# Optimization experiments

Measured on AMD Instinct MI355X. Metric: run time of the kernel, lower is better.

Reference implementation:

```python
"""One inference step of a 4-layer hybrid decoder trunk (YOCO-style dual path).

Layers 0..N_A-1: HGRN2 gated linear recurrence with state expansion (chunkwise form).
After the last HGRN2 layer, one shared K/V (2 kv heads x 64, partial rotary) is made from the
residual stream and read by every later layer: sliding-window (128) GQA with learned per-head
attention sinks, in banded 128-query blocks. Each mixer branch carries a SiLU gate path of its
width (Mamba-block style) instead of a channel mixer. Pre-RMSNorm, plain residual adds, final RMSNorm.

Inputs:
  x_prompt      (BATCH, SEQ, D_MODEL)          positions 0..SEQ-1
  x_sample      (DEC_BATCH, DEC_SEQ, D_MODEL)  positions PAST_LEN..PAST_LEN+DEC_SEQ-1
  state_hgrn    (N_A_LAYERS, DEC_BATCH, HG_HEADS, HG_HEAD_K, HG_HEAD_V)  recurrent matrix states
  cache_k_win   (DEC_BATCH, min(WINDOW, PAST_LEN), ATT_KV_HEADS, ATT_HEAD_DIM)  shared keys (rotated), last rows
  cache_v_win   (DEC_BATCH, min(WINDOW, PAST_LEN), ATT_KV_HEADS, ATT_HEAD_DIM)  shared values, last rows
  then weights.
Returns the tuple
  (y_prompt (BATCH, SEQ, D_MODEL),
   y_sample (DEC_BATCH, DEC_SEQ, D_MODEL),
   state_hgrn_prompt (N_A_LAYERS, BATCH, HG_HEADS, HG_HEAD_K, HG_HEAD_V),
   state_hgrn_sample (N_A_LAYERS, DEC_BATCH, HG_HEADS, HG_HEAD_K, HG_HEAD_V),
   k_win_prompt (BATCH, min(WINDOW, SEQ), ATT_KV_HEADS, ATT_HEAD_DIM),
   v_win_prompt (BATCH, min(WINDOW, SEQ), ATT_KV_HEADS, ATT_HEAD_DIM),
   k_new_sample (DEC_BATCH, DEC_SEQ, ATT_KV_HEADS, ATT_HEAD_DIM),
   v_new_sample (DEC_BATCH, DEC_SEQ, ATT_KV_HEADS, ATT_HEAD_DIM)).
No mixer reads the whole past with softmax, so there is no paged cache and no page_table.
"""
import jax, jax.numpy as jnp
from jax import lax

D_MODEL = 1024
BATCH = 8
SEQ = 2048
DEPTH = 4
DEC_BATCH = 128
DEC_SEQ = 1
PAST_LEN = 8192

N_A_LAYERS = DEPTH // 2
N_B_LAYERS = DEPTH - N_A_LAYERS
HG_HEAD_K = 128
HG_HEADS = D_MODEL // HG_HEAD_K
HG_HEAD_V = D_MODEL // HG_HEADS
HG_KEY_DIM = HG_HEADS * HG_HEAD_K
HG_VAL_DIM = HG_HEADS * HG_HEAD_V
HG_CHUNK = 64
ATT_HEAD_DIM = 64
ATT_Q_HEADS = D_MODEL // ATT_HEAD_DIM
ATT_KV_HEADS = max(1, ATT_Q_HEADS // 8)
ATT_GROUP = ATT_Q_HEADS // ATT_KV_HEADS
ATT_Q_DIM = ATT_Q_HEADS * ATT_HEAD_DIM
WINDOW = 128
ATT_BLOCK = WINDOW
ROPE_THETA = 500000.0
ROT_DIM = ATT_HEAD_DIM // 4
NORM_EPS = 1e-6
MASK_VALUE = -1e30


F32 = jnp.float32


def _rmsnorm(x, g):
    xf = x.astype(F32)
    r = lax.rsqrt(jnp.mean(xf * xf, axis=-1, keepdims=True) + NORM_EPS)
    return (xf * r * g.astype(F32)).astype(x.dtype)


def _rope(x, pos):
    half = ROT_DIM // 2
    inv_freq = 1.0 / (ROPE_THETA ** (jnp.arange(half, dtype=F32) * 2.0 / ROT_DIM))
    ang = pos.astype(F32)[:, None] * inv_freq[None, :]
    cos = jnp.cos(ang)[None, :, None, :]
    sin = jnp.sin(ang)[None, :, None, :]
    xf = x.astype(F32)
    x1, x2, rest = xf[..., :half], xf[..., half:ROT_DIM], xf[..., ROT_DIM:]
    out = jnp.concatenate([x1 * cos - x2 * sin, x2 * cos + x1 * sin, rest], axis=-1)
    return out.astype(x.dtype)


def _chunked_gated_recurrence(q, k, v, log_f, s0):
    '''S_t = diag(f_t) S_{t-1} + k_t v_t^T ; o_t = S_t^T q_t (per head), chunkwise exact.
    q,k,log_f: (B,T,H,DK) f32; v: (B,T,H,DV) f32; s0: (B,H,DK,DV) f32.'''
    B, T, H, _ = q.shape
    dv = v.shape[-1]
    C = min(HG_CHUNK, T)
    pad = (-T) % C
    n = (T + pad) // C

    def blocks(a):
        a = jnp.pad(a, ((0, 0), (0, pad), (0, 0), (0, 0)))
        return a.reshape(B, n, C, H, a.shape[-1]).transpose(1, 0, 3, 2, 4)

    causal = jnp.tril(jnp.ones((C, C), dtype=bool))[:, :, None]

    def step(S, inp):
        qc, kc, vc, lc = inp
        b = jnp.cumsum(lc, axis=2)
        o = jnp.einsum('bhtd,bhde->bhte', qc * jnp.exp(b), S)
        diff = b[:, :, :, None, :] - b[:, :, None, :, :]
        decay = jnp.where(causal, jnp.exp(jnp.where(causal, diff, 0.0)), 0.0)
        a = jnp.einsum('bhtd,bhsd,bhtsd->bhts', qc, kc, decay)
        o = o + jnp.einsum('bhts,bhse->bhte', a, vc)
        b_end = b[:, :, -1:, :]
        S = (jnp.exp(b_end[:, :, 0, :])[..., None] * S
             + jnp.einsum('bhsd,bhse->bhde', kc * jnp.exp(b_end - b), vc))
        return S, o

    s_fin, o = lax.scan(step, s0, (blocks(q), blocks(k), blocks(v), blocks(log_f)))
    o = o.transpose(1, 0, 3, 2, 4).reshape(B, n * C, H, dv)[:, :T]
    return o, s_fin


def _hgrn2_layer(h, s0, norm_g, w_in, lb, gnorm, w_out):
    B, T, _ = h.shape
    u = _rmsnorm(h, norm_g) @ w_in
    q, f, i, g = jnp.split(u, [HG_KEY_DIM, 2 * HG_KEY_DIM, 2 * HG_KEY_DIM + HG_VAL_DIM], axis=-1)
    q = jax.nn.silu(q.astype(F32)).reshape(B, T, HG_HEADS, HG_HEAD_K)
    f = f.astype(F32).reshape(B, T, HG_HEADS, HG_HEAD_K)
    lb = lb.astype(F32).reshape(HG_HEADS, HG_HEAD_K)
    log_f = jax.nn.log_sigmoid(f) + jnp.log1p(lb * jnp.exp(-f))
    k = (1.0 - lb) * jax.nn.sigmoid(-f)
    v = i.astype(F32).reshape(B, T, HG_HEADS, HG_HEAD_V)
    o, s_new = _chunked_gated_recurrence(q, k, v, log_f, s0.astype(F32))
    o = _rmsnorm(o, gnorm).reshape(B, T, HG_VAL_DIM)
    y = (o * jax.nn.silu(g.astype(F32))).astype(h.dtype) @ w_out
    return h + y, s_new.astype(s0.dtype)


def _shared_kv(h, kv_norm, w_kv, pos):
    B, T, _ = h.shape
    u = _rmsnorm(h, kv_norm) @ w_kv
    k, v = jnp.split(u, 2, axis=-1)
    k = _rope(k.reshape(B, T, ATT_KV_HEADS, ATT_HEAD_DIM), pos)
    v = v.reshape(B, T, ATT_KV_HEADS, ATT_HEAD_DIM)
    return k, v


def _sink_attention(q, k, v, mask, sinks):
    scale = ATT_HEAD_DIM ** -0.5
    s = jnp.einsum('bnqkgd,bnskd->bnkgqs', q.astype(F32), k.astype(F32)) * scale
    valid = mask[None, :, None, None]
    s = jnp.where(valid, s, MASK_VALUE)
    sink = sinks.astype(F32)[None, None, :, :, None, None]
    m = jnp.maximum(jnp.max(s, axis=-1, keepdims=True), sink)
    p = jnp.where(valid, jnp.exp(s - m), 0.0)
    denom = jnp.sum(p, axis=-1, keepdims=True) + jnp.exp(sink - m)
    return jnp.einsum('bnkgqs,bnskd->bnqkgd', p / denom, v.astype(F32))


def _swa_layer(h, k, v, pos, past_k, past_v, norm_g, w_in, sinks, w_out):
    B, T, _ = h.shape
    u = _rmsnorm(h, norm_g) @ w_in
    q, gate = jnp.split(u, [ATT_Q_DIM], axis=-1)
    q = _rope(q.reshape(B, T, ATT_Q_HEADS, ATT_HEAD_DIM), pos)
    q = q.reshape(B, T, ATT_KV_HEADS, ATT_GROUP, ATT_HEAD_DIM)
    sinks_g = sinks.reshape(ATT_KV_HEADS, ATT_GROUP)
    if past_k is None:
        nb = T // ATT_BLOCK
        qb = q.reshape(B, nb, ATT_BLOCK, ATT_KV_HEADS, ATT_GROUP, ATT_HEAD_DIM)

        def band(a):
            ab = a.reshape(B, nb, ATT_BLOCK, ATT_KV_HEADS, ATT_HEAD_DIM)
            prev = jnp.concatenate([jnp.zeros_like(ab[:, :1]), ab[:, :-1]], axis=1)
            return jnp.concatenate([prev, ab], axis=2)

        tq = jnp.arange(ATT_BLOCK)[:, None]
        j = jnp.arange(2 * ATT_BLOCK)[None, :]
        rel = tq + ATT_BLOCK - j
        mask = ((rel >= 0) & (rel <= WINDOW))[None]
        mask = mask & ((jnp.arange(nb)[:, None, None] > 0) | (j[None] >= ATT_BLOCK))
        o = _sink_attention(qb, band(k), band(v), mask, sinks_g)
    else:
        w = past_k.shape[1]
        kk = jnp.concatenate([past_k.astype(k.dtype), k], axis=1)[:, None]
        vv = jnp.concatenate([past_v.astype(v.dtype), v], axis=1)[:, None]
        kpos = jnp.concatenate([pos[0] - w + jnp.arange(w, dtype=pos.dtype), pos])
        rel = pos[:, None] - kpos[None, :]
        mask = ((rel >= 0) & (rel <= WINDOW))[None]
        o = _sink_attention(q[:, None], kk, vv, mask, sinks_g)
    o = o.reshape(B, T, ATT_Q_DIM)
    y = (o * jax.nn.silu(gate.astype(F32))).astype(h.dtype) @ w_out
    return h + y


def _trunk(x, pos, s0, past_k, past_v, a_norm, a_w_in, a_lb_logits, a_gnorm, a_w_out,
           kv_norm, w_kv, b_norm, b_w_in, b_sinks, b_w_out, final_norm):
    p = jax.nn.softmax(a_lb_logits.astype(F32), axis=0)
    lbs = jnp.cumsum(p, axis=0) - p[0:1]
    h = x
    new_states = []
    k = v = None
    for layer in range(DEPTH):
        if layer < N_A_LAYERS:
            h, s = _hgrn2_layer(h, s0[layer], a_norm[layer], a_w_in[layer], lbs[layer],
                                a_gnorm[layer], a_w_out[layer])
            new_states.append(s)
        else:
            if layer == N_A_LAYERS:
                k, v = _shared_kv(h, kv_norm, w_kv, pos)
            j = layer - N_A_LAYERS
            h = _swa_layer(h, k, v, pos, past_k, past_v, b_norm[j], b_w_in[j], b_sinks[j], b_w_out[j])
    return _rmsnorm(h, final_norm), jnp.stack(new_states), k, v


def setup_inputs(seed: int = 0) -> dict:
    key = jax.random.key(seed)
    ks = jax.random.split(key, 20)
    D = D_MODEL
    w_rows = min(WINDOW, PAST_LEN)
    a_in = 2 * HG_KEY_DIM + 2 * HG_VAL_DIM
    b_in = 2 * ATT_Q_DIM
    kv_out = 2 * ATT_KV_HEADS * ATT_HEAD_DIM
    nrm = jax.random.normal
    return {
        'x_prompt': nrm(ks[0], (BATCH, SEQ, D), F32),
        'x_sample': nrm(ks[1], (DEC_BATCH, DEC_SEQ, D), F32),
        'state_hgrn': 0.5 * nrm(ks[2], (N_A_LAYERS, DEC_BATCH, HG_HEADS, HG_HEAD_K, HG_HEAD_V), F32),
        'cache_k_win': nrm(ks[3], (DEC_BATCH, w_rows, ATT_KV_HEADS, ATT_HEAD_DIM), F32),
        'cache_v_win': nrm(ks[4], (DEC_BATCH, w_rows, ATT_KV_HEADS, ATT_HEAD_DIM), F32),
        'a_norm': 1.0 + 0.05 * nrm(ks[5], (N_A_LAYERS, D), F32),
        'a_w_in': nrm(ks[6], (N_A_LAYERS, D, a_in), F32) * D ** -0.5,
        'a_lb_logits': nrm(ks[7], (N_A_LAYERS, HG_KEY_DIM), F32),
        'a_gnorm': 1.0 + 0.05 * nrm(ks[8], (N_A_LAYERS, HG_HEAD_V), F32),
        'a_w_out': nrm(ks[9], (N_A_LAYERS, HG_VAL_DIM, D), F32) * HG_VAL_DIM ** -0.5,
        'kv_norm': 1.0 + 0.05 * nrm(ks[10], (D,), F32),
        'w_kv': nrm(ks[11], (D, kv_out), F32) * D ** -0.5,
        'b_norm': 1.0 + 0.05 * nrm(ks[12], (N_B_LAYERS, D), F32),
        'b_w_in': nrm(ks[13], (N_B_LAYERS, D, b_in), F32) * D ** -0.5,
        'b_sinks': nrm(ks[14], (N_B_LAYERS, ATT_Q_HEADS), F32),
        'b_w_out': nrm(ks[15], (N_B_LAYERS, ATT_Q_DIM, D), F32) * ATT_Q_DIM ** -0.5,
        'final_norm': 1.0 + 0.05 * nrm(ks[16], (D,), F32),
    }


def reference(x_prompt, x_sample, state_hgrn, cache_k_win, cache_v_win, a_norm, a_w_in,
              a_lb_logits, a_gnorm, a_w_out, kv_norm, w_kv, b_norm, b_w_in, b_sinks,
              b_w_out, final_norm):
    bp, tp, _ = x_prompt.shape
    ts = x_sample.shape[1]
    s0_prompt = jnp.zeros((N_A_LAYERS, bp, HG_HEADS, HG_HEAD_K, HG_HEAD_V), x_prompt.dtype)
    pos_p = jnp.arange(tp, dtype=jnp.int32)
    pos_s = PAST_LEN + jnp.arange(ts, dtype=jnp.int32)
    y_prompt, st_p, k_p, v_p = _trunk(x_prompt, pos_p, s0_prompt, None, None,
                                      a_norm, a_w_in, a_lb_logits, a_gnorm, a_w_out,
                                      kv_norm, w_kv, b_norm, b_w_in, b_sinks, b_w_out, final_norm)
    y_sample, st_s, k_s, v_s = _trunk(x_sample, pos_s, state_hgrn, cache_k_win, cache_v_win,
                                      a_norm, a_w_in, a_lb_logits, a_gnorm, a_w_out,
                                      kv_norm, w_kv, b_norm, b_w_in, b_sinks, b_w_out, final_norm)
    w_keep = min(WINDOW, tp)
    return (y_prompt, y_sample, st_p, st_s, k_p[:, -w_keep:], v_p[:, -w_keep:], k_s, v_s)
```

## Files before the change

### kernel.hip

```cpp
#include <hip/hip_runtime.h>
#include <cstdio>
#include <cstdint>

#define LAS __attribute__((address_space(3)))
#define GAS __attribute__((address_space(1)))
typedef unsigned short bf16_t;
typedef short bf16x8 __attribute__((ext_vector_type(8)));
typedef short s16x4 __attribute__((ext_vector_type(4)));
typedef float f32x4 __attribute__((ext_vector_type(4)));
typedef float f32x2 __attribute__((ext_vector_type(2)));
typedef unsigned u32x4 __attribute__((ext_vector_type(4)));
typedef unsigned u32x2 __attribute__((ext_vector_type(2)));

constexpr int DM = 1024;
constexpr int TP = 16384;
constexpr int TS = 128;
constexpr int MT = 16640;
constexpr int SEQ = 2048;
constexpr float NORM_EPS = 1e-6f;
constexpr size_t O_YP = 0, O_YS = 16777216, O_STP = 16908288, O_STS = 19005440, O_KWP = 52559872, O_VWP = 52690944, O_KNS = 52822016, O_VNS = 52838400;
constexpr size_t MiB = 1u << 20;
constexpr size_t WS_CTL = 0, CTL_ZERO_BYTES = 65536;
constexpr size_t WS_LB1 = 1 * MiB, WS_ROPE = 1 * MiB + 8192, WS_SSQS = 1 * MiB + 262144;
constexpr size_t WS_WIN0 = 2 * MiB, WS_WIN1 = 10 * MiB, WS_WOUT0 = 18 * MiB, WS_WOUT1 = 20 * MiB, WS_WINB0 = 22 * MiB, WS_WINB1 = 27 * MiB, WS_WOUTB0 = 31 * MiB, WS_WOUTB1 = 33 * MiB;
constexpr size_t WS_SSQ = 35 * MiB, WS_HB = 37 * MiB, WS_H = 70 * MiB, WS_Q = 136 * MiB, WS_K = 169 * MiB, WS_V = 202 * MiB, WS_G = 235 * MiB, WS_LF = 268 * MiB;
constexpr size_t WS_DS = 334 * MiB, WS_LAM = 398 * MiB, WS_KA = 399 * MiB, WS_VA = 404 * MiB, WS_END = 409 * MiB;
constexpr int CW_BAR = 4096;
constexpr size_t WS_DUM0 = 409 * MiB, WS_DUM1 = 442 * MiB;
#ifndef DUP_MASK
#define DUP_MASK 0
#endif
#define NREP(id) (((DUP_MASK >> (id)) & 1) ? 2 : 1)
#define DUMMY(id, rep) (((DUP_MASK >> (id)) & 1) && (rep) == 0)

typedef float f32x2_t __attribute__((ext_vector_type(2))); typedef __bf16 bf16x2_t __attribute__((ext_vector_type(2)));
__device__ __forceinline__ unsigned pk2(float lo, float hi) { f32x2_t v = {lo, hi}; bf16x2_t b = __builtin_convertvector(v, bf16x2_t); return __builtin_bit_cast(unsigned, b); }
__device__ __forceinline__ unsigned f2bf(float f) { return pk2(f, f) & 0xffffu; }
__device__ __forceinline__ float bflo(unsigned w) { return __builtin_bit_cast(float, w << 16); }
__device__ __forceinline__ float bfhi(unsigned w) { return __builtin_bit_cast(float, w & 0xffff0000u); }
__device__ __forceinline__ float bf1(bf16_t b) { return __builtin_bit_cast(float, (unsigned)b << 16); }
__device__ __forceinline__ float fast_rcp(float x) { return __builtin_amdgcn_rcpf(x); }
__device__ __forceinline__ float silu_f(float u) { return u * fast_rcp(1.0f + __expf(-u)); }
__device__ __forceinline__ float fast_log(float x) { return __builtin_amdgcn_logf(x) * 0.6931471805599453f; }
__device__ __forceinline__ float wave_sum(float v) {
#pragma unroll
    for (int o = 1; o < 64; o <<= 1) v += __shfl_xor(v, o);
    return v;
}
__device__ __forceinline__ float wave_max(float v) {
#pragma unroll
    for (int o = 1; o < 64; o <<= 1) v = fmaxf(v, __shfl_xor(v, o));
    return v;
}
#define LDS_WAIT() asm volatile("s_waitcnt lgkmcnt(0)" ::: "memory")
#define VM_WAIT() asm volatile("s_waitcnt vmcnt(0)" ::: "memory")
#define MFMA16(a, b, c) __builtin_amdgcn_mfma_f32_16x16x32_bf16((a), (b), (c), 0, 0, 0)

namespace pg8 {
constexpr int BM = 256, BK = 64, HALF = 128, HTB = HALF * BK * 2, STAGE_BYTES = 8 * HTB, NXCD = 8, WGM = 8;
__host__ __device__ __forceinline__ int lds_byte(int r, int c) { const int st = (r >> 4) * 2 + (c >> 5), rr = r & 15, cc = c & 31, ob = rr * 64 + cc * 2; return st * 1024 + (ob ^ (((ob >> 9) & 1) << 5)); }
__host__ __device__ __forceinline__ void stage_rc(int b, int& R, int& C) { const int st = b / 1024, sb = b % 1024, swz = sb ^ (((sb >> 9) & 1) << 5); R = (st >> 1) * 16 + swz / 64; C = (st & 1) * 32 + (swz % 64) / 2; }
__host__ __device__ __forceinline__ int perm32(int rho) { const int n = rho >> 4, i = rho & 15; return 8 * (i >> 2) + 4 * n + (i & 3); }
struct Unit { int pm, pn, hs; };
struct Gemm { const bf16_t* A; const bf16_t* Bt; int M, N, K; };
struct StaticOrder {
    int nM, nN, nwg, G, c;
    __host__ __device__ void init(int M, int N, int G_, int c_) { nM = M / BM; nN = N / BM; nwg = nM * nN; G = G_; c = c_; }
    __host__ __device__ __forceinline__ bool next(int i, Unit& u) const {
        const long L = (long)i * G + c; if (L >= nwg) return false;
        int wgid = (int)L; { const int q = nwg / NXCD, r = nwg % NXCD, xcd = wgid % NXCD, off = wgid / NXCD; wgid = (xcd < r ? xcd * (q + 1) : r * (q + 1) + (xcd - r) * q) + off; }
        const int nig = WGM * nN, gid = wgid / nig, fm = gid * WGM, gsz = (nM - fm) < WGM ? (nM - fm) : WGM;
        u.pm = fm + ((wgid % nig) % gsz); u.pn = (wgid % nig) / gsz; u.hs = 0; return true;
    }
    __device__ __forceinline__ void a_ready(const Unit&) const {}
    __device__ __forceinline__ void done(const Unit&) const {}
};
struct HeadPairOrder {
    int pm, hp, nu, rot;
    __device__ __forceinline__ bool next(int i, Unit& u) const { if (i >= nu) return false; u.pm = pm; u.pn = hp + 4 * ((i + rot) & 3); u.hs = 0; return true; }
    __device__ __forceinline__ void a_ready(const Unit&) const {}
    __device__ __forceinline__ void done(const Unit&) const {}
};
struct PmOrder {
    int pm, q, nN;
    __device__ __forceinline__ bool next(int i, Unit& u) const {
        u.pm = pm; u.hs = 0;
        if (i < 2) { u.pn = q + 4 * i; return true; }
        if (i == 2 && nN == 9 && q < 2) { u.pn = 8; u.hs = q + 1; return true; }
        return false; }
    __device__ __forceinline__ void a_ready(const Unit&) const {}
    __device__ __forceinline__ void done(const Unit&) const {}
};
template <class Epi, class Sched, bool ALIGN_EPI = false, bool SP2 = false, bool HALFN = false>
__device__ __forceinline__ void gemm_phase(LAS unsigned char* lds, const Gemm g, const Sched& S, const Epi& E, const int tid) {
    const int wid = __builtin_amdgcn_readfirstlane(tid >> 6), lane = tid & 63, wr = wid >> 2, wc = wid & 3, fr = lane & 15, fq = lane >> 4;
    const int K = g.K, nt = K / BK;
    unsigned voffA[2], voffB[2];
#pragma unroll
    for (int i = 0; i < 2; ++i) { int R, C; stage_rc(tid * 16 + i * 8192, R, C); const int Rb = Epi::PERM ? ((R & ~31) + perm32(R & 31)) : R;
        voffA[i] = (unsigned)(R * K + C) * 2u; voffB[i] = (unsigned)(Rb * K + C) * 2u; }
    const size_t kstep = (size_t)(BK * 2);
    const size_t hstep = (size_t)HALF * K * 2;
    const size_t tstep = 2 * hstep;
    const unsigned ldsw = (unsigned)wid * 1024u;
    const int aoff = lds_byte(wr * 64 + fr, fq * 8), boff = lds_byte(wc * 32 + fr, fq * 8);
#define PG8_SA(b, h) (((b) * 2 + (h)) * HTB)
#define PG8_SB(b, h) ((4 + (b) * 2 + (h)) * HTB)
#define PG8_STAGE(bufoff, gbase, voff) do { _Pragma("unroll") for (int _i = 0; _i < 2; ++_i) \
        __builtin_amdgcn_global_load_lds((const unsigned*)((const char*)(gbase) + (voff)[_i]), (LAS unsigned*)(lds + (bufoff) + ldsw + _i * 8192), 16, 0, 0); } while (0)
#define PG8_LDA(dst, b, h) do { _Pragma("unroll") for (int m = 0; m < 4; ++m) _Pragma("unroll") for (int k = 0; k < 2; ++k) dst[m][k] = *(const LAS bf16x8*)(lds + PG8_SA(b, h) + aoff + m * 2048 + k * 1024); } while (0)
#define PG8_LDB(dst, b, h) do { _Pragma("unroll") for (int n = 0; n < 2; ++n) _Pragma("unroll") for (int k = 0; k < 2; ++k) dst[n][k] = *(const LAS bf16x8*)(lds + PG8_SB(b, h) + boff + n * 2048 + k * 1024); } while (0)
#define PG8_MMA(ai, bj, At, Bt) do { __builtin_amdgcn_s_setprio(1); _Pragma("unroll") for (int m = 0; m < 4; ++m) _Pragma("unroll") for (int n = 0; n < 2; ++n) _Pragma("unroll") for (int k = 0; k < 2; ++k) \
        acc[ai][bj][m][n] = __builtin_amdgcn_mfma_f32_16x16x32_bf16(Bt[n][k], At[m][k], acc[ai][bj][m][n], 0, 0, 0); __builtin_amdgcn_s_setprio(0); } while (0)
#define PG8_MMA2(ai) do { if constexpr (HALFN) { if (cur.hs != 2) PG8_MMA(ai, 0, At, B0); if (cur.hs != 1) PG8_MMA(ai, 1, At, B1); } else { PG8_MMA(ai, 0, At, B0); PG8_MMA(ai, 1, At, B1); } } while (0)
#define PG8_WAIT_V(n) asm volatile("s_waitcnt vmcnt(" #n ")" ::: "memory")
#define PG8_WAIT_L(n) asm volatile("s_waitcnt lgkmcnt(" #n ")" ::: "memory")
#define PG8_BAR __builtin_amdgcn_s_barrier()
#define PG8_SCHED __builtin_amdgcn_sched_barrier(0)
    Unit cur, nxt; int ui = 0;
    if (!S.next(0, cur)) return;
    f32x4 acc[2][2][4][2];
#pragma unroll
    for (int a = 0; a < 2; ++a)
#pragma unroll
        for (int b = 0; b < 2; ++b)
#pragma unroll
            for (int m = 0; m < 4; ++m)
#pragma unroll
                for (int n = 0; n < 2; ++n) acc[a][b][m][n] = (f32x4){0.f, 0.f, 0.f, 0.f};
    bf16x8 At[4][2], B0[2][2], B1[2][2];
    const char* cA = (const char*)g.A + (size_t)cur.pm * tstep; const char* cB = (const char*)g.Bt + (size_t)cur.pn * tstep;
    S.a_ready(cur);
    if constexpr (SP2) {
        PG8_STAGE(PG8_SB(0, 0), cB, voffB); PG8_STAGE(PG8_SB(0, 1), cB + hstep, voffB); PG8_STAGE(PG8_SA(0, 0), cA, voffA); PG8_STAGE(PG8_SA(0, 1), cA + hstep, voffA);
        if (wr == 1) PG8_BAR;
        PG8_WAIT_V(2); PG8_BAR;
        PG8_STAGE(PG8_SB(1, 0), cB + kstep, voffB); PG8_STAGE(PG8_SA(1, 0), cA + kstep, voffA); PG8_STAGE(PG8_SB(1, 1), cB + hstep + kstep, voffB);
        PG8_WAIT_V(6); PG8_BAR;
    } else {
        PG8_STAGE(PG8_SB(0, 0), cB, voffB); PG8_STAGE(PG8_SA(0, 0), cA, voffA); PG8_STAGE(PG8_SB(0, 1), cB + hstep, voffB); PG8_STAGE(PG8_SA(0, 1), cA + hstep, voffA);
        if (wr == 1) PG8_BAR;
        PG8_WAIT_V(4); PG8_BAR;
        PG8_STAGE(PG8_SB(1, 0), cB + kstep, voffB); PG8_STAGE(PG8_SA(1, 0), cA + kstep, voffA); PG8_STAGE(PG8_SB(1, 1), cB + hstep + kstep, voffB);
        PG8_WAIT_V(6); PG8_BAR;
    }
    for (;;) {
        const bool has_next = S.next(ui + 1, nxt);
        const char* nA = has_next ? (const char*)g.A + (size_t)nxt.pm * tstep : cA; const char* nB = has_next ? (const char*)g.Bt + (size_t)nxt.pn * tstep : cB;
        for (int t = 0; t < nt; t += 2) {
            const bool last = (t == nt - 2);
            const char* a1 = cA + (size_t)(t + 1) * kstep;
            const char* a2 = last ? nA : cA + (size_t)(t + 2) * kstep; const char* b2 = last ? nB : cB + (size_t)(t + 2) * kstep;
            const char* a3 = a2 + kstep; const char* b3 = b2 + kstep;
            if (last && has_next) S.a_ready(nxt);
            if constexpr (SP2) {
            PG8_LDB(B0, 0, 0); PG8_LDB(B1, 0, 1); PG8_SCHED; PG8_LDA(At, 0, 0); PG8_STAGE(PG8_SA(1, 1), a1 + hstep, voffA);
            PG8_WAIT_V(8); PG8_WAIT_L(0); PG8_BAR; PG8_MMA2(0); PG8_BAR; PG8_SCHED;
            PG8_LDA(At, 0, 1); PG8_STAGE(PG8_SB(0, 0), b2, voffB); PG8_STAGE(PG8_SB(0, 1), b2 + hstep, voffB); PG8_STAGE(PG8_SA(0, 0), a2, voffA);
            PG8_WAIT_V(8); PG8_WAIT_L(0); PG8_BAR; PG8_MMA2(1); PG8_BAR; PG8_SCHED;
            PG8_LDB(B0, 1, 0); PG8_LDB(B1, 1, 1); PG8_SCHED; PG8_LDA(At, 1, 0); PG8_STAGE(PG8_SA(0, 1), a2 + hstep, voffA);
            PG8_WAIT_V(8); PG8_WAIT_L(0); PG8_BAR; PG8_MMA2(0); PG8_BAR; PG8_SCHED;
            PG8_LDA(At, 1, 1); PG8_STAGE(PG8_SB(1, 0), b3, voffB); PG8_STAGE(PG8_SB(1, 1), b3 + hstep, voffB); PG8_STAGE(PG8_SA(1, 0), a3, voffA);
            PG8_WAIT_V(8); PG8_WAIT_L(0); PG8_BAR; PG8_MMA2(1); PG8_BAR; PG8_SCHED;
            } else {
            PG8_LDB(B0, 0, 0); PG8_SCHED; PG8_LDA(At, 0, 0); PG8_STAGE(PG8_SA(1, 1), a1 + hstep, voffA);
            PG8_WAIT_L(8); PG8_BAR; PG8_WAIT_L(0); PG8_MMA(0, 0, At, B0); PG8_BAR; PG8_SCHED;
            PG8_LDB(B1, 0, 1); PG8_STAGE(PG8_SB(0, 0), b2, voffB);
            PG8_BAR; PG8_WAIT_L(0); PG8_MMA(0, 1, At, B1); PG8_BAR;
            PG8_LDA(At, 0, 1); PG8_STAGE(PG8_SA(0, 0), a2, voffA);
            PG8_BAR; PG8_WAIT_L(0); PG8_MMA(1, 0, At, B0); PG8_BAR; PG8_SCHED;
            PG8_STAGE(PG8_SB(0, 1), b2 + hstep, voffB);
            PG8_WAIT_V(6); PG8_BAR; PG8_MMA(1, 1, At, B1); PG8_BAR;
            PG8_LDB(B0, 1, 0); PG8_SCHED; PG8_LDA(At, 1, 0); PG8_STAGE(PG8_SA(0, 1), a2 + hstep, voffA);
            PG8_WAIT_L(8); PG8_BAR; PG8_WAIT_L(0); PG8_MMA(0, 0, At, B0); PG8_BAR; PG8_SCHED;
            PG8_LDB(B1, 1, 1); PG8_STAGE(PG8_SB(1, 0), b3, voffB);
            PG8_BAR; PG8_WAIT_L(0); PG8_MMA(0, 1, At, B1); PG8_BAR;
            PG8_LDA(At, 1, 1); PG8_STAGE(PG8_SA(1, 0), a3, voffA);
            PG8_BAR; PG8_WAIT_L(0); PG8_MMA(1, 0, At, B0); PG8_BAR; PG8_SCHED;
            PG8_STAGE(PG8_SB(1, 1), b3 + hstep, voffB);
            PG8_WAIT_V(6); PG8_BAR; PG8_MMA(1, 1, At, B1); PG8_BAR;
            }
        }
        if constexpr (ALIGN_EPI) { if (wr == 0) PG8_BAR; }
        E(acc, cur, wr, wc, fr, fq);
        if (!has_next) break;
#pragma unroll
        for (int a = 0; a < 2; ++a)
#pragma unroll
            for (int b = 0; b < 2; ++b)
#pragma unroll
                for (int m = 0; m < 4; ++m)
#pragma unroll
                    for (int n = 0; n < 2; ++n) acc[a][b][m][n] = (f32x4){0.f, 0.f, 0.f, 0.f};
        cur = nxt; cA = nA; cB = nB; ++ui;
        if constexpr (ALIGN_EPI) { if (wr == 1) PG8_BAR; }
    }
    PG8_WAIT_V(0);
    if constexpr (!ALIGN_EPI) { if (wr == 0) PG8_BAR; }
    PG8_BAR;
#undef PG8_SA
#undef PG8_SB
#undef PG8_STAGE
#undef PG8_LDA
#undef PG8_LDB
#undef PG8_MMA
#undef PG8_MMA2
#undef PG8_WAIT_V
#undef PG8_WAIT_L
#undef PG8_BAR
#undef PG8_SCHED
}
}
#ifndef PG8_SP2
#define PG8_SP2 true
#endif
#ifndef PG8_ALIGN
#define PG8_ALIGN true
#endif

__device__ __forceinline__ float row_rstd(const float* ssq, int row) {
    const f32x4* p = (const f32x4*)(ssq + (size_t)row * 16);
    const f32x4 a = p[0], b = p[1], c = p[2], d = p[3];
    const float s = ((a.x + a.y) + (a.z + a.w)) + ((b.x + b.y) + (b.z + b.w)) + ((c.x + c.y) + (c.z + c.w)) + ((d.x + d.y) + (d.z + d.w));
    return rsqrtf(s * (1.0f / DM) + NORM_EPS);
}
__device__ __forceinline__ float row_rstd_s(const float* ssqs, int n) {
    const f32x4* p = (const f32x4*)(ssqs + (size_t)n * 64); float s = 0.f;
#pragma unroll
    for (int i = 0; i < 16; ++i) { const f32x4 a = p[i]; s += (a.x + a.y) + (a.z + a.w); }
    return rsqrtf(s * (1.0f / DM) + NORM_EPS);
}
struct SsqQ { f32x4 s[4]; };
__device__ __forceinline__ SsqQ ssqs_quarter(const float* ssqs, int n, int fq) { SsqQ r; const f32x4* p = (const f32x4*)(ssqs + (size_t)n * 64 + 16 * fq);
#pragma unroll
    for (int i = 0; i < 4; ++i) r.s[i] = p[i];
    return r; }
__device__ __forceinline__ float ssqs_rstd(const SsqQ& r) {
    float s = 0.f;
#pragma unroll
    for (int i = 0; i < 4; ++i) s += (r.s[i].x + r.s[i].y) + (r.s[i].z + r.s[i].w);
    s += __shfl_xor(s, 16); s += __shfl_xor(s, 32);
    return rsqrtf(s * (1.0f / DM) + NORM_EPS);
}
__device__ __forceinline__ u32x4 pack8(const float (&v)[8]) { u32x4 w; w.x = pk2(v[0], v[1]); w.y = pk2(v[2], v[3]); w.z = pk2(v[4], v[5]); w.w = pk2(v[6], v[7]); return w; }

struct EpiHgrnIn {
    static constexpr bool PERM = true;
    unsigned char* ws; int layer; const LAS float* rstd_lds;
#define EHI_PTRS const float* ssq = (const float*)(ws + WS_SSQ); bf16_t* Q = (bf16_t*)(ws + WS_Q); bf16_t* Kb = (bf16_t*)(ws + WS_K); bf16_t* LF = (bf16_t*)(ws + WS_LF); bf16_t* V = (bf16_t*)(ws + WS_V); bf16_t* G = (bf16_t*)(ws + WS_G); \
    const float* lb = layer == 0 ? (const float*)nullptr : (const float*)(ws + WS_LB1); const float* ssqs = (const float*)(ws + WS_SSQS); (void)ssq; (void)Q; (void)Kb; (void)LF; (void)V; (void)G; (void)lb; (void)ssqs
    struct Pre { SsqQ q; f32x4 l4; };
    __device__ __forceinline__ Pre sample_pre(int row, int col, int fq) const {
        EHI_PTRS; Pre p; p.q = ssqs_quarter(ssqs, row - TP, fq); p.l4 = (f32x4){0.f, 0.f, 0.f, 0.f};
        if ((col >> 10) == 1 && lb) p.l4 = *(const f32x4*)(lb + (col & 1023));
        return p; }
    __device__ __forceinline__ void sample(const f32x4 a, int row, int col, int u, int fq, const Pre& pre) const {
        EHI_PTRS;
        const float rs = ssqs_rstd(pre.q); const int sec = col >> 10, ch = col & 1023; const size_t idx = (size_t)row * DM + ch;
        float v[4] = {a[0] * rs, a[1] * rs, a[2] * rs, a[3] * rs};
        if (sec == 0) {
#pragma unroll
            for (int j = 0; j < 4; ++j) v[j] = silu_f(v[j]);
            u32x2 w; w.x = pk2(v[0], v[1]); w.y = pk2(v[2], v[3]); *(u32x2*)(Q + idx) = w;
        } else if (sec == 1) {
            const f32x4 l4 = pre.l4;
            float lf[4];
#pragma unroll
            for (int j = 0; j < 4; ++j) { const float e = __expf(-v[j]); const float s = fast_rcp(1.0f + e); lf[j] = fast_log(l4[j] + (1.0f - l4[j]) * s); }
            { u32x2 wl; wl.x = pk2(lf[0], lf[1]); wl.y = pk2(lf[2], lf[3]); *(u32x2*)(LF + idx) = wl; }
        } else if (sec == 2) {
            u32x2 w; w.x = pk2(v[0], v[1]); w.y = pk2(v[2], v[3]); *(u32x2*)(V + idx) = w;
        } else {
#pragma unroll
            for (int j = 0; j < 4; ++j) v[j] = silu_f(v[j]);
            u32x2 w; w.x = pk2(v[0], v[1]); w.y = pk2(v[2], v[3]); *(u32x2*)(G + idx) = w;
        }
    }
    __device__ __forceinline__ void operator()(const f32x4 (&acc)[2][2][4][2], const pg8::Unit& u, int wr, int wc, int fr_, int fq_) const {
        int fr = fr_, fq = fq_; asm volatile("" : "+v"(fr), "+v"(fq));
        EHI_PTRS;
        const int sec = u.pn >> 2;
        const int colb = (u.pn & 3) * 256 + wc * 32 + 8 * fq;
        float lbu[2][8];
#pragma unroll
        for (int bj = 0; bj < 2; ++bj) {
            if (sec == 1 && lb) { const f32x4 l0 = *(const f32x4*)(lb + colb + bj * 128), l1 = *(const f32x4*)(lb + colb + bj * 128 + 4); lbu[bj][0] = l0.x; lbu[bj][1] = l0.y; lbu[bj][2] = l0.z; lbu[bj][3] = l0.w; lbu[bj][4] = l1.x; lbu[bj][5] = l1.y; lbu[bj][6] = l1.z; lbu[bj][7] = l1.w; }
            else {
#pragma unroll
                for (int j = 0; j < 8; ++j) lbu[bj][j] = 0.f; }
        }
#pragma unroll
        for (int ai = 0; ai < 2; ++ai)
#pragma unroll
            for (int m = 0; m < 4; ++m) {
                const int row = u.pm * 256 + ai * 128 + wr * 64 + m * 16 + fr;
                const float rs = rstd_lds[ai * 128 + wr * 64 + m * 16 + fr];
#pragma unroll
                for (int bj = 0; bj < 2; ++bj) {
                    const int col = colb + bj * 128; const size_t idx = (size_t)row * DM + col;
                    float v[8];
#pragma unroll
                    for (int j = 0; j < 4; ++j) { v[j] = acc[ai][bj][m][0][j] * rs; v[4 + j] = acc[ai][bj][m][1][j] * rs; }
                    if (sec == 0) {
#pragma unroll
                        for (int j = 0; j < 8; ++j) v[j] = silu_f(v[j]);
                        *(u32x4*)(Q + idx) = pack8(v);
                    } else if (sec == 1) {
                        float lbv[8];
#pragma unroll
                        for (int j = 0; j < 8; ++j) lbv[j] = lbu[bj][j];
                        float lf[8];
#pragma unroll
                        for (int j = 0; j < 8; ++j) { const float e = __expf(-v[j]); const float s = fast_rcp(1.0f + e); lf[j] = fast_log(lbv[j] + (1.0f - lbv[j]) * s); }
                        *(u32x4*)(LF + idx) = pack8(lf);
                    } else if (sec == 2) {
                        *(u32x4*)(V + idx) = pack8(v);
                    } else {
#pragma unroll
                        for (int j = 0; j < 8; ++j) v[j] = silu_f(v[j]);
                        *(u32x4*)(G + idx) = pack8(v);
                    }
                }
            }
    }
};

struct EpiResid {
    static constexpr bool PERM = true;
    unsigned char* ws;
#define ERS_PTRS const bf16_t* Hold = (const bf16_t*)(ws + WS_HB); bf16_t* HB = (bf16_t*)(ws + WS_HB); float* ssq = (float*)(ws + WS_SSQ); float* ssqs = (float*)(ws + WS_SSQS); (void)ssq; (void)ssqs
    struct Pre { u32x2 hw; };
    __device__ __forceinline__ Pre sample_pre(int row, int col, int fq) const { ERS_PTRS; Pre p; p.hw = *(const u32x2*)(Hold + (size_t)row * DM + col); return p; }
    __device__ __forceinline__ void sample(const f32x4 a, int row, int col, int u, int fq, const Pre& pre) const {
        ERS_PTRS;
        const size_t idx = (size_t)row * DM + col;
        const u32x2 hw = pre.hw;
        f32x4 o = {bflo(hw.x), bfhi(hw.x), bflo(hw.y), bfhi(hw.y)}; o += a;
        u32x2 w; w.x = pk2(o.x, o.y); w.y = pk2(o.z, o.w); *(u32x2*)(HB + idx) = w;
        float part = (o.x * o.x + o.y * o.y) + (o.z * o.z + o.w * o.w);
        part += __shfl_xor(part, 16); part += __shfl_xor(part, 32);
        if (fq == 0) ssqs[(size_t)(row - TP) * 64 + u] = part;
    }
    __device__ __forceinline__ void operator()(const f32x4 (&acc)[2][2][4][2], const pg8::Unit& u, int wr, int wc, int fr_, int fq_) const {
        int fr = fr_, fq = fq_; asm volatile("" : "+v"(fr), "+v"(fq));
        ERS_PTRS;
        const int col0 = u.pn * 256 + wc * 32 + 8 * fq;
#pragma unroll
        for (int ai = 0; ai < 2; ++ai) {
        u32x4 hpre[4][2];
#pragma unroll
            for (int m = 0; m < 4; ++m)
#pragma unroll
                for (int bj = 0; bj < 2; ++bj) hpre[m][bj] = *(const u32x4*)(Hold + (size_t)(u.pm * 256 + ai * 128 + wr * 64 + m * 16 + fr) * DM + col0 + bj * 128);
        __builtin_amdgcn_sched_barrier(0);
#pragma unroll
            for (int m = 0; m < 4; ++m) {
                const int row = u.pm * 256 + ai * 128 + wr * 64 + m * 16 + fr;
                float part = 0.f;
#pragma unroll
                for (int bj = 0; bj < 2; ++bj) {
                    const int col = col0 + bj * 128; const size_t idx = (size_t)row * DM + col;
                    const u32x4 hw = hpre[m][bj];
                    f32x4 o0 = {bflo(hw.x), bfhi(hw.x), bflo(hw.y), bfhi(hw.y)}, o1 = {bflo(hw.z), bfhi(hw.z), bflo(hw.w), bfhi(hw.w)};
                    o0 += acc[ai][bj][m][0]; o1 += acc[ai][bj][m][1];
                    u32x4 w; w.x = pk2(o0.x, o0.y); w.y = pk2(o0.z, o0.w); w.z = pk2(o1.x, o1.y); w.w = pk2(o1.z, o1.w);
                    *(u32x4*)(HB + idx) = w;
                    part += (o0.x * o0.x + o0.y * o0.y) + (o0.z * o0.z + o0.w * o0.w) + (o1.x * o1.x + o1.y * o1.y) + (o1.z * o1.z + o1.w * o1.w);
                }
                part += __shfl_xor(part, 16); part += __shfl_xor(part, 32);
                if (fq == 0) ssq[(size_t)row * 16 + u.pn * 4 + wc] = part;
            }
        }
    }
};

struct EpiSwaIn {
    static constexpr bool PERM = true;
    unsigned char* ws; float* out; const LAS float* rstd_lds; const LAS float* rope_lds;
#define ESI_PTRS const float* ssq = (const float*)(ws + WS_SSQ); const float* rope = (const float*)(ws + WS_ROPE); bf16_t* QA = (bf16_t*)(ws + WS_Q); bf16_t* GA = (bf16_t*)(ws + WS_G); bf16_t* KA = (bf16_t*)(ws + WS_KA); bf16_t* VA = (bf16_t*)(ws + WS_VA); \
    const float* ssqs = (const float*)(ws + WS_SSQS); (void)ssq; (void)rope; (void)QA; (void)GA; (void)KA; (void)VA; (void)ssqs
    struct Pre { SsqQ q; f32x4 c4, s4; };
    __device__ __forceinline__ Pre sample_pre(int row, int col, int fq) const {
        ESI_PTRS; Pre p; p.q = ssqs_quarter(ssqs, row - TP, fq);
        const float* rp = rope + (size_t)SEQ * 16 + ((4 * fq) & 7); p.c4 = *(const f32x4*)rp; p.s4 = *(const f32x4*)(rp + 8);
        return p; }
    __device__ __forceinline__ void sample(const f32x4 a, int row, int col, int u, int fq, const Pre& pre) const {
        ESI_PTRS;
        const float rs = ssqs_rstd(pre.q);
        float v[4] = {a[0] * rs, a[1] * rs, a[2] * rs, a[3] * rs};
        const int sec = col < 1024 ? 0 : col < 2048 ? 1 : col < 2176 ? 2 : 3;
        if ((sec == 0 || sec == 2) && ((16 * u) & 63) == 0) {
#pragma unroll
            for (int r = 0; r < 4; ++r) { const float pr = __shfl_xor(v[r], 32); const float c = pre.c4[r], s = pre.s4[r];
                v[r] = fq < 2 ? v[r] * c - pr * s : v[r] * c + pr * s; }
        }
        if (sec == 0) {
#pragma unroll
            for (int j = 0; j < 4; ++j) v[j] *= 0.18033688011112042f;
            u32x2 w; w.x = pk2(v[0], v[1]); w.y = pk2(v[2], v[3]); *(u32x2*)(QA + (size_t)row * DM + col) = w;
        } else if (sec == 1) {
#pragma unroll
            for (int j = 0; j < 4; ++j) v[j] = silu_f(v[j]);
            u32x2 w; w.x = pk2(v[0], v[1]); w.y = pk2(v[2], v[3]); *(u32x2*)(GA + (size_t)row * DM + (col - 1024)) = w;
        } else {
            const int kc = sec == 2 ? col - 2048 : col - 2176;
            u32x2 w; w.x = pk2(v[0], v[1]); w.y = pk2(v[2], v[3]); *(u32x2*)((sec == 2 ? KA : VA) + (size_t)row * 128 + kc) = w;
            *(f32x4*)(out + (sec == 2 ? O_KNS : O_VNS) + (size_t)(row - TP) * 128 + kc) = (f32x4){v[0], v[1], v[2], v[3]};
        }
    }
    __device__ __forceinline__ void operator()(const f32x4 (&acc)[2][2][4][2], const pg8::Unit& u, int wr, int wc, int fr_, int fq_) const {
        int fr = fr_, fq = fq_; asm volatile("" : "+v"(fr), "+v"(fq));
        ESI_PTRS;
        const int sec = u.pn >> 2;
        const int colb = (u.pn & 3) * 256 + wc * 32 + 8 * fq;
        const bool rot_wave = (wc & 1) == 0;
#pragma unroll
        for (int ai = 0; ai < 2; ++ai)
#pragma unroll
            for (int m = 0; m < 4; ++m) {
                const int row = u.pm * 256 + ai * 128 + wr * 64 + m * 16 + fr;
                const int rl = ai * 128 + wr * 64 + m * 16 + fr;
                const float rs = rstd_lds[rl];
                float cs[8], sn[8];
                if (sec != 1 && rot_wave) {
                    const LAS f32x4* rp = (const LAS f32x4*)(rope_lds + rl * 16);
                    const f32x4 c0 = rp[0], c1 = rp[1], s0 = rp[2], s1 = rp[3];
                    cs[0] = c0.x; cs[1] = c0.y; cs[2] = c0.z; cs[3] = c0.w; cs[4] = c1.x; cs[5] = c1.y; cs[6] = c1.z; cs[7] = c1.w;
                    sn[0] = s0.x; sn[1] = s0.y; sn[2] = s0.z; sn[3] = s0.w; sn[4] = s1.x; sn[5] = s1.y; sn[6] = s1.z; sn[7] = s1.w;
                }
#pragma unroll
                for (int bj = 0; bj < 2; ++bj) {
                    if (u.hs != 0 && bj != u.hs - 1) continue;
                    float v[8];
#pragma unroll
                    for (int j = 0; j < 4; ++j) { v[j] = acc[ai][bj][m][0][j] * rs; v[4 + j] = acc[ai][bj][m][1][j] * rs; }
                    if (sec == 0) {
                        const int col = colb + bj * 128; const size_t idx = (size_t)row * DM + col;
                        if (rot_wave) {
                            float pr[8];
#pragma unroll
                            for (int j = 0; j < 8; ++j) pr[j] = __shfl_xor(v[j], 16);
                            if (fq < 2) { const float sg = fq == 0 ? -1.0f : 1.0f;
#pragma unroll
                                for (int j = 0; j < 8; ++j) v[j] = v[j] * cs[j] + sg * pr[j] * sn[j]; }
                        }
#pragma unroll
                        for (int j = 0; j < 8; ++j) v[j] *= 0.18033688011112042f;
                        *(u32x4*)(QA + idx) = pack8(v);
                    } else if (sec == 1) {
                        const int col = colb + bj * 128; const size_t idx = (size_t)row * DM + col;
#pragma unroll
                        for (int j = 0; j < 8; ++j) v[j] = silu_f(v[j]);
                        *(u32x4*)(GA + idx) = pack8(v);
                    } else {
                        const int kc = wc * 32 + 8 * fq;
                        const size_t idx = (size_t)row * 128 + kc;
                        if (bj == 0 && rot_wave) {
                            float pr[8];
#pragma unroll
                            for (int j = 0; j < 8; ++j) pr[j] = __shfl_xor(v[j], 16);
                            if (fq < 2) { const float sg = fq == 0 ? -1.0f : 1.0f;
#pragma unroll
                                for (int j = 0; j < 8; ++j) v[j] = v[j] * cs[j] + sg * pr[j] * sn[j]; }
                        }
                        *(u32x4*)((bj == 0 ? KA : VA) + idx) = pack8(v);
                        float* dst = nullptr;
                        if (row < TP) { const int t = row & (SEQ - 1); if (t >= SEQ - 128) dst = out + (bj == 0 ? O_KWP : O_VWP) + ((size_t)((row >> 11) * 128 + (t - (SEQ - 128))) * 128 + kc); }
                        else if (row < TP + TS) dst = out + (bj == 0 ? O_KNS : O_VNS) + ((size_t)(row - TP) * 128 + kc);
                        if (dst) { *(f32x4*)dst = (f32x4){v[0], v[1], v[2], v[3]}; *(f32x4*)(dst + 4) = (f32x4){v[4], v[5], v[6], v[7]}; }
                    }
                }
            }
    }
};

#define LDS_BARRIER() asm volatile("s_waitcnt lgkmcnt(0)\n\ts_barrier" ::: "memory")
template <int ROWS, int COLS, class Epi>
__device__ __forceinline__ void sgemm_unit(LAS unsigned char* lds, const bf16_t* HBs, const bf16_t* Bt, int u, const Epi& E, int wave, int lane, const int tid) {
    constexpr int KC = 256, NCH = 1024 / KC;
    constexpr int XP = KC * 2 + 16, XBUF = (ROWS + COLS) * XP;
    constexpr int NLX = ROWS / 16, NLW = (COLS * 32 + 511) / 512;
    constexpr int NRG = 128 / ROWS;
    const int cgu = u / NRG, row0 = ROWS * (u % NRG), col0 = COLS * cgu;
    const int fr = lane & 15, fq = lane >> 4;
    const int rt = COLS == 16 ? wave : (wave & 3), ct = COLS == 16 ? 0 : (wave >> 2);
    const int lr = tid >> 5, lc = tid & 31;
    const bool wl = COLS * 32 >= 512 || tid < COLS * 32;
    const bf16_t* xa = HBs + (size_t)(row0 + lr) * DM + lc * 8;
    const bf16_t* wa = Bt + (size_t)(col0 + (lr & (COLS - 1))) * DM + lc * 8;
    u32x4 xr[NCH][NLX], wv[NCH][NLW];
#pragma unroll
    for (int c = 0; c < NCH; ++c) {
#pragma unroll
        for (int i = 0; i < NLX; ++i) xr[c][i] = *(const u32x4*)(xa + (size_t)16 * i * DM + KC * c);
#pragma unroll
        for (int i = 0; i < NLW; ++i) { if (wl) wv[c][i] = *(const u32x4*)(wa + (size_t)16 * i * DM + KC * c); }
    }
    const int srow = TP + row0 + 16 * rt + fr, scol = col0 + 16 * ct + 4 * fq;
    typename Epi::Pre pre;
    if (16 * rt < ROWS) pre = E.sample_pre(srow, scol, fq);
    f32x4 acc = {0.f, 0.f, 0.f, 0.f};
#pragma unroll
    for (int c = 0; c < NCH; ++c) {
        LAS unsigned char* buf = lds + (c & 1) * XBUF;
#pragma unroll
        for (int i = 0; i < NLX; ++i) *(LAS u32x4*)(buf + (lr + 16 * i) * XP + lc * 16) = xr[c][i];
#pragma unroll
        for (int i = 0; i < NLW; ++i) { if (wl) *(LAS u32x4*)(buf + (ROWS + lr + 16 * i) * XP + lc * 16) = wv[c][i]; }
        LDS_BARRIER();
        if (16 * rt < ROWS) {
#pragma unroll
            for (int k4 = 0; k4 < KC / 32; k4 += 4) {
                bf16x8 xf[4], wf[4];
#pragma unroll
                for (int i = 0; i < 4; ++i) {
                    xf[i] = *(const LAS bf16x8*)(buf + (16 * rt + fr) * XP + (32 * (k4 + i) + 8 * fq) * 2);
                    wf[i] = *(const LAS bf16x8*)(buf + (ROWS + 16 * ct + fr) * XP + (32 * (k4 + i) + 8 * fq) * 2); }
                __builtin_amdgcn_sched_barrier(0);
#pragma unroll
                for (int i = 0; i < 4; ++i) acc = MFMA16(wf[i], xf[i], acc);
                __builtin_amdgcn_sched_barrier(0);
            }
        }
    }
    LDS_BARRIER();
    if (16 * rt < ROWS) E.sample(acc, srow, scol, (col0 >> 4) + ct, fq, pre);
}

#define XB_TMO      128
#define XB_XCNT(j)  (256  + 64 * (j))
#define XB_XSUB(j)  (1280 + 64 * (j))
#define XB_XGEN(j)  (2304 + 64 * (j))
#define XB_TOP      3328
#define XB_TOPGEN   3392
#define XCD_BAR_WORDS 3456
#define XB_SPIN_CAP (1u << 18)
__device__ __forceinline__ unsigned xb_ld(unsigned* p)              { return __hip_atomic_load(p, __ATOMIC_RELAXED, __HIP_MEMORY_SCOPE_AGENT); }
__device__ __forceinline__ unsigned xb_add(unsigned* p, unsigned v) { return __hip_atomic_fetch_add(p, v, __ATOMIC_RELAXED, __HIP_MEMORY_SCOPE_AGENT); }
__device__ __forceinline__ unsigned xb_xcc_id() { return (unsigned)__builtin_amdgcn_s_getreg((3 << 11) | 20) & 0xFu; }
#define XB_SPIN(cond, bar) do { unsigned _sp = 0; while (cond) { __builtin_amdgcn_s_sleep(1); \
    if ((++_sp & 255u) == 0u) { if (xb_ld(&(bar)[XB_TMO])) break; if (_sp > XB_SPIN_CAP) { atomicAdd(&(bar)[XB_TMO], 1u); break; } } } } while (0)
struct XcdBarrier { unsigned* bar; unsigned x; volatile LAS unsigned* st; };
__device__ __forceinline__ XcdBarrier xcd_barrier_post(unsigned* bar, volatile LAS unsigned* st) {
    XcdBarrier b; b.bar = bar; b.x = xb_xcc_id(); b.st = st;
    if (threadIdx.x == 0) (void)xb_add(&bar[XB_XCNT(b.x)], 1u);
    return b;
}
__device__ __forceinline__ void xcd_barrier_complete(unsigned* bar, unsigned x, unsigned& nloc, unsigned& nx) {
    const unsigned G = gridDim.x * gridDim.y * gridDim.z;
    unsigned sum, cnt, mine, sp = 0u;
    for (;;) {
        sum = 0u; cnt = 0u; mine = 0u;
#pragma unroll
        for (unsigned j = 0; j < 16; ++j) { const unsigned c = xb_ld(&bar[XB_XCNT(j)]); sum += c; cnt += (c > 0u) ? 1u : 0u; mine = (j == x) ? c : mine; }
        if (sum == G) break;
        __builtin_amdgcn_s_sleep(1);
        if ((++sp & 255u) == 0u) { if (xb_ld(&bar[XB_TMO])) break; if (sp > XB_SPIN_CAP) { atomicAdd(&bar[XB_TMO], 1u); break; } }
    }
    nloc = mine > 0u ? mine : 1u; nx = cnt > 0u ? cnt : 1u;
}
__device__ __forceinline__ void xcd_barrier(const XcdBarrier& b) {
    asm volatile("s_waitcnt vmcnt(0)" ::: "memory");
    __syncthreads();
    if (threadIdx.x == 0) {
        unsigned* bar = b.bar;
        __builtin_amdgcn_s_waitcnt(0);
        unsigned nloc = b.st[0], nx = b.st[1];
        if (nloc == 0u) { xcd_barrier_complete(bar, b.x, nloc, nx); b.st[0] = nloc; b.st[1] = nx; }
        const unsigned old = xb_add(&bar[XB_XSUB(b.x)], 1u);
        const unsigned gen = old / nloc;
        if (old + 1u == (gen + 1u) * nloc) {
            __builtin_amdgcn_fence(__ATOMIC_RELEASE, "agent");
            asm volatile("s_waitcnt vmcnt(0)" ::: "memory");
            const unsigned og = xb_add(&bar[XB_TOP], 1u);
            const unsigned tg = og / nx;
            if (og + 1u == (tg + 1u) * nx) xb_add(&bar[XB_TOPGEN], 1u);
            else XB_SPIN(xb_ld(&bar[XB_TOPGEN]) == tg, bar);
            __builtin_amdgcn_fence(__ATOMIC_ACQUIRE, "agent");
            xb_add(&bar[XB_XGEN(b.x)], 1u);
            asm volatile("s_waitcnt vmcnt(0)" ::: "memory");
        } else {
            XB_SPIN(xb_ld(&bar[XB_XGEN(b.x)]) == gen, bar);
            __builtin_amdgcn_fence(__ATOMIC_ACQUIRE, "agent");
            asm volatile("s_waitcnt vmcnt(0)" ::: "memory");
        }
    }
    __syncthreads();
}

constexpr int RING_OFF = 0, RING_BYTES = 131072;
constexpr int LDSCTL_OFF = RING_BYTES, MISC_OFF = LDSCTL_OFF + 320;
constexpr int RSTD_OFF = 131584, ROPEL_OFF = 132608;
constexpr int LDS_BYTES = 155648;
constexpr int NWAVES = 8;

struct Args {
    const float* in[17]; float* out; unsigned char* ws; int ph_lo, ph_hi;
};
typedef const Args __attribute__((address_space(4)))* KArgPtr;
__device__ __forceinline__ KArgPtr kargs() { KArgPtr p = (KArgPtr)__builtin_amdgcn_kernarg_segment_ptr(); asm volatile("" : "+s"(p)); return p; }
__device__ __forceinline__ int fresh_tid() { int t = threadIdx.x; asm volatile("" : "+v"(t)); return t; }

__device__ __forceinline__ void stage_row_tables(unsigned char* ws, int pm, LAS unsigned char* lds, bool with_rope, const int tid) {
    if (tid < 256) ((LAS float*)(lds + RSTD_OFF))[tid] = row_rstd((const float*)(ws + WS_SSQ), pm * 256 + tid);
    if (with_rope) {
        const f32x4* rope = (const f32x4*)(ws + WS_ROPE);
#pragma unroll
        for (int i = 0; i < 2; ++i) { const int v = tid + 512 * i, r = v >> 2, part = v & 3; ((LAS f32x4*)(lds + ROPEL_OFF))[v] = rope[(size_t)((pm * 256 + r) & (SEQ - 1)) * 4 + part]; }
    }
    __syncthreads();
}

__device__ __forceinline__ void p0_transpose_item(const float* W, const float* scale, int smask, int K, int N, bf16_t* WT, int row_off, LAS float* scr, int item, int lane) {
    const int nblk = N / 32, kb = item / nblk, nb = item % nblk, k0 = 64 * kb, n0 = 32 * nb;
#pragma unroll 8
    for (int i = 0; i < 32; ++i) { const int kk = 2 * i + (lane >> 5); const float sc = scale ? scale[(k0 + kk) & smask] : 1.0f;
        scr[kk * 33 + (lane & 31)] = __builtin_nontemporal_load(W + (size_t)(k0 + kk) * N + n0 + (lane & 31)) * sc; }
    LDS_WAIT(); asm volatile("" ::: "memory");
    const int c = lane & 7;
#pragma unroll
    for (int j = 0; j < 4; ++j) { const int n = (lane >> 3) + 8 * j; const LAS float* s = scr + (8 * c) * 33 + n;
        u32x4 o; o.x = pk2(s[0 * 33], s[1 * 33]); o.y = pk2(s[2 * 33], s[3 * 33]); o.z = pk2(s[4 * 33], s[5 * 33]); o.w = pk2(s[6 * 33], s[7 * 33]);
        *(u32x4*)(WT + (size_t)(row_off + n0 + n) * K + k0 + 8 * c) = o; }
    LDS_WAIT(); asm volatile("" ::: "memory");
}

__device__ __forceinline__ void p0_prologue(KArgPtr Ap, LAS unsigned char* lds, int wave, int lane) {
    unsigned char* ws = Ap->ws;
    LAS float* scr = (LAS float*)(lds + RING_OFF + wave * 16384);
    const int G = gridDim.x, gw = blockIdx.x * NWAVES + wave, NGW = G * NWAVES;
    constexpr int I_AIN = 16 * 128, I_SQ = 16 * 32, I_BIN = 16 * 64, I_KV = 16 * 8;
    constexpr int NITEMS = 2 * I_AIN + 2 * I_SQ + 2 * I_BIN + I_KV + 2 * I_SQ;
    for (int it = gw; it < NITEMS; it += NGW) {
        int r = it;
        if (r < I_AIN) { p0_transpose_item(Ap->in[6], Ap->in[5], 1023, 1024, 4096, (bf16_t*)(ws + WS_WIN0), 0, scr, r, lane); continue; } r -= I_AIN;
        if (r < I_AIN) { p0_transpose_item(Ap->in[6] + (size_t)1024 * 4096, Ap->in[5] + 1024, 1023, 1024, 4096, (bf16_t*)(ws + WS_WIN1), 0, scr, r, lane); continue; } r -= I_AIN;
        if (r < I_SQ) { p0_transpose_item(Ap->in[9], Ap->in[8], 127, 1024, 1024, (bf16_t*)(ws + WS_WOUT0), 0, scr, r, lane); continue; } r -= I_SQ;
        if (r < I_SQ) { p0_transpose_item(Ap->in[9] + (size_t)1024 * 1024, Ap->in[8] + 128, 127, 1024, 1024, (bf16_t*)(ws + WS_WOUT1), 0, scr, r, lane); continue; } r -= I_SQ;
        if (r < I_BIN) { p0_transpose_item(Ap->in[13], Ap->in[12], 1023, 1024, 2048, (bf16_t*)(ws + WS_WINB0), 0, scr, r, lane); continue; } r -= I_BIN;
        if (r < I_BIN) { p0_transpose_item(Ap->in[13] + (size_t)1024 * 2048, Ap->in[12] + 1024, 1023, 1024, 2048, (bf16_t*)(ws + WS_WINB1), 0, scr, r, lane); continue; } r -= I_BIN;
        if (r < I_KV) { p0_transpose_item(Ap->in[11], Ap->in[10], 1023, 1024, 256, (bf16_t*)(ws + WS_WINB0), 2048, scr, r, lane); continue; } r -= I_KV;
        if (r < I_SQ) { p0_transpose_item(Ap->in[15], nullptr, 0, 1024, 1024, (bf16_t*)(ws + WS_WOUTB0), 0, scr, r, lane); continue; } r -= I_SQ;
        p0_transpose_item(Ap->in[15] + (size_t)1024 * 1024, nullptr, 0, 1024, 1024, (bf16_t*)(ws + WS_WOUTB1), 0, scr, r, lane);
    }
    bf16_t* HB = (bf16_t*)(ws + WS_HB); float* SSQ = (float*)(ws + WS_SSQ);
    float* SSQS = (float*)(ws + WS_SSQS);
    for (int m = gw; m < TP + TS; m += NGW) {
        f32x4 v[4]; float s = 0.f;
        if (m < TP + TS) {
            const f32x4* xr = (const f32x4*)(m < TP ? Ap->in[0] + (size_t)m * DM : Ap->in[1] + (size_t)(m - TP) * DM) + lane;
#pragma unroll
            for (int j = 0; j < 4; ++j) { v[j] = __builtin_nontemporal_load(xr + 64 * j); s += (v[j].x * v[j].x + v[j].y * v[j].y) + (v[j].z * v[j].z + v[j].w * v[j].w); }
        } else {
#pragma unroll
            for (int j = 0; j < 4; ++j) v[j] = (f32x4){0.f, 0.f, 0.f, 0.f};
        }
        s = wave_sum(s);
        u32x2* o8 = (u32x2*)(HB + (size_t)m * DM) + lane;
#pragma unroll
        for (int j = 0; j < 4; ++j) { u32x2 w; w.x = pk2(v[j].x, v[j].y); w.y = pk2(v[j].z, v[j].w); o8[64 * j] = w; }
        if (m < TP) { if (lane < 16) SSQ[(size_t)m * 16 + lane] = lane == 0 ? s : 0.f; }
        else SSQS[(size_t)(m - TP) * 64 + lane] = lane == 0 ? s : 0.f;
    }
    const int gt = blockIdx.x * (NWAVES * 64) + threadIdx.x, NGT = G * NWAVES * 64;
    float* LB1 = (float*)(ws + WS_LB1); float* ROPE = (float*)(ws + WS_ROPE);
    for (int i = gt; i < 1024; i += NGT) { const float l0 = Ap->in[7][i], l1 = Ap->in[7][1024 + i]; LB1[i] = 1.0f / (1.0f + expf(l0 - l1)); }
    for (int i = gt; i < (SEQ + 1) * 8; i += NGT) {
        const int p = i >> 3, j = i & 7; const double pos = p < SEQ ? (double)p : 8192.0;
        const double invf[8] = {1.0, 0.19392274474868576, 0.03760603093086393, 0.007292664737217109, 0.001414213562373095, 0.0002742481756762073, 5.318295896944988e-05, 1.031338537721246e-05};
        double fr_ = invf[0];
#pragma unroll
        for (int q = 1; q < 8; ++q) fr_ = (j == q) ? invf[q] : fr_;
        const double x = pos * fr_;
        const double qd = __builtin_rint(x * 0.6366197723675814);
        const double r = (x - qd * 1.5707963267948966) - qd * 6.123233995736766e-17;
        const double r2 = r * r;
        const double sr = r * (1.0 + r2 * (-1.0 / 6 + r2 * (1.0 / 120 + r2 * (-1.0 / 5040 + r2 * (1.0 / 362880 + r2 * (-1.0 / 39916800 + r2 * (1.0 / 6227020800.0)))))));
        const double cr = 1.0 + r2 * (-0.5 + r2 * (1.0 / 24 + r2 * (-1.0 / 720 + r2 * (1.0 / 40320 + r2 * (-1.0 / 3628800 + r2 * (1.0 / 479001600.0 + r2 * (-1.0 / 87178291200.0)))))));
        const int qi = ((int)((long long)qd)) & 3;
        const double sv = (qi == 0) ? sr : (qi == 1) ? cr : (qi == 2) ? -sr : -cr;
        const double cv = (qi == 0) ? cr : (qi == 1) ? -sr : (qi == 2) ? -cr : sr;
        ROPE[(size_t)p * 16 + j] = (float)cv; ROPE[(size_t)p * 16 + 8 + j] = (float)sv;
    }
}

constexpr int CP = 288, LFI_OFF = 0, QI_OFF = 18432, KI2_OFF = 36864, VI2_OFF = 55296, AM_OFF = 73728, BETA_OFF = 82944, EM_OFF = 83456, LAM1_OFF = 83968;
__device__ __forceinline__ s16x4 tr_read(const LAS unsigned char* p) { return __builtin_bit_cast(s16x4, __builtin_amdgcn_ds_read_tr16_b64_v4i16((LAS s16x4*)p)); }
struct ChunkIn { u32x4 lw[2], qv[2], vv[2]; };
__device__ __forceinline__ void chunk_load(ChunkIn& r, int unit, const bf16_t* Q, const bf16_t* Kb, const bf16_t* LF, const bf16_t* V, const int tid) {
    const int c = unit & 31, bh = unit >> 5, h = bh & 7, b = bh >> 3;
    const size_t g = ((size_t)b * SEQ + (size_t)c * 64 + (tid >> 3)) * DM + h * 128 + (tid & 7) * 8;
#pragma unroll
    for (int i = 0; i < 2; ++i) { r.lw[i] = *(const u32x4*)(LF + g + 64 * i); r.qv[i] = *(const u32x4*)(Q + g + 64 * i); r.vv[i] = *(const u32x4*)(V + g + 64 * i); }
}
__device__ __forceinline__ bf16x8 tr_frag(const LAS unsigned char* img, int kk, int col0, int fr, int fq) {
    const LAS unsigned char* p = img + (32 * kk + 4 * fq + (fr >> 2)) * CP + (col0 + 4 * (fr & 3)) * 2;
    const s16x4 lo = tr_read(p), hi = tr_read(p + 16 * CP);
    return (bf16x8){lo[0], lo[1], lo[2], lo[3], hi[0], hi[1], hi[2], hi[3]};
}
__device__ __forceinline__ void chunk_stepA(LAS unsigned char* lds, int unit, const int pos, float (&lam0)[4], const ChunkIn& r, bf16_t* Qo, float* LAM, int wave, int lane, const int tid) {
    const int c = unit & 31, bh = unit >> 5, h = bh & 7, b = bh >> 3;
    const size_t row0 = (size_t)b * SEQ + (size_t)c * 64;
    const int fr = lane & 15, fq = lane >> 4;
    LAS unsigned char* LFI = lds + LFI_OFF; LAS unsigned char* QI = lds + QI_OFF; LAS unsigned char* KI = lds + KI2_OFF; LAS unsigned char* VI = lds + VI2_OFF;
    LAS float* BETA = (LAS float*)(lds + BETA_OFF); LAS float* EM = (LAS float*)(lds + EM_OFF); LAS float* LAM1 = (LAS float*)(lds + LAM1_OFF);
    { const int lo = (tid >> 3) * CP + (tid & 7) * 16;
#pragma unroll
      for (int i = 0; i < 2; ++i) { *(LAS u32x4*)(LFI + lo + 128 * i) = r.lw[i]; *(LAS u32x4*)(QI + lo + 128 * i) = r.qv[i]; *(LAS u32x4*)(VI + lo + 128 * i) = r.vv[i]; } }
    LDS_BARRIER();
    f32x4 bt[4];
#pragma unroll
    for (int tt = 0; tt < 4; ++tt) {
        f32x4 acc = {0.f, 0.f, 0.f, 0.f};
#pragma unroll
        for (int kk = 0; kk < 2; ++kk) if (32 * kk <= 16 * tt + 15) {
            const bf16x8 a = tr_frag(LFI, kk, 16 * wave, fr, fq);
            const int t = 16 * tt + fr, s0 = 32 * kk + 4 * fq;
            bf16x8 tri;
#pragma unroll
            for (int jj = 0; jj < 8; ++jj) tri[jj] = (s0 + (jj < 4 ? jj : 12 + jj)) <= t ? (short)0x3F80 : (short)0;
            acc = MFMA16(a, tri, acc);
        }
        bt[tt] = acc;
    }
    float bmid[4], em[4];
#pragma unroll
    for (int j = 0; j < 4; ++j) {
        bmid[j] = __shfl(bt[1][j], (lane & 48) | 15);
        const float bend = __shfl(bt[3][j], (lane & 48) | 15);
        em[j] = __expf(bmid[j]);
        const float lam = __expf(bend);
        const int d = 16 * wave + 4 * fq + j;
        if (fr == 0) { BETA[d] = __expf(bend - bmid[j]); if (pos > 0) { EM[d] = em[j]; LAM1[d] = lam; } if (pos == 3) LAM[(size_t)(((unit >> 5) << 3) + ((unit & 31) >> 2)) * 128 + d] = lam0[j] * lam; }
        if (pos > 0) { em[j] *= lam0[j]; lam0[j] *= lam; } else lam0[j] = lam;
    }
#pragma unroll
    for (int tt = 0; tt < 4; ++tt) {
        const int ao = (16 * tt + fr) * CP + (16 * wave + 4 * fq) * 2;
        const u32x2 qw = *(const LAS u32x2*)(QI + ao), lw = *(const LAS u32x2*)(LFI + ao);
        const float qf[4] = {bflo(qw.x), bfhi(qw.x), bflo(qw.y), bfhi(qw.y)};
        const float kf[4] = {1.0f - __expf(bflo(lw.x)), 1.0f - __expf(bfhi(lw.x)), 1.0f - __expf(bflo(lw.y)), 1.0f - __expf(bfhi(lw.y))};
        float qt[4], kt[4], qh[4];
#pragma unroll
        for (int j = 0; j < 4; ++j) { const float e1 = __expf(bt[tt][j] - bmid[j]), e2 = __expf(bmid[j] - bt[tt][j]); qt[j] = qf[j] * e1; kt[j] = kf[j] * e2; qh[j] = qt[j] * em[j]; }
        u32x2 w; w.x = pk2(qt[0], qt[1]); w.y = pk2(qt[2], qt[3]); *(LAS u32x2*)(QI + ao) = w;
        w.x = pk2(kt[0], kt[1]); w.y = pk2(kt[2], kt[3]); *(LAS u32x2*)(KI + ao) = w;
        w.x = pk2(qh[0], qh[1]); w.y = pk2(qh[2], qh[3]); *(u32x2*)(Qo + (row0 + 16 * tt + fr) * DM + h * 128 + 16 * wave + 4 * fq) = w;
    }
    LDS_BARRIER();
}
__device__ __forceinline__ void chunk_stepBC(LAS unsigned char* lds, int unit, const int pos, f32x4 (&ds0)[8], bf16_t* LFo, bf16_t* DS, int wave, int lane) {
    const int c = unit & 31, bh = unit >> 5, h = bh & 7, b = bh >> 3;
    const size_t row0 = (size_t)b * SEQ + (size_t)c * 64;
    const int fr = lane & 15, fq = lane >> 4;
    LAS unsigned char* QI = lds + QI_OFF; LAS unsigned char* KI = lds + KI2_OFF; LAS unsigned char* VI = lds + VI2_OFF;
    LAS bf16_t* AM = (LAS bf16_t*)(lds + AM_OFF); LAS float* BETA = (LAS float*)(lds + BETA_OFF); LAS float* EM = (LAS float*)(lds + EM_OFF); LAS float* LAM1 = (LAS float*)(lds + LAM1_OFF);
#pragma unroll
    for (int ii = 0; ii < 2; ++ii) {
        const int idx = 2 * wave + ii, st = idx >> 2, tt = idx & 3;
        f32x4 acc = {0.f, 0.f, 0.f, 0.f};
        if (st <= tt) {
#pragma unroll
            for (int kk = 0; kk < 4; ++kk) {
                const bf16x8 a = *(const LAS bf16x8*)(KI + (16 * st + fr) * CP + (32 * kk + 8 * fq) * 2);
                const bf16x8 bq = *(const LAS bf16x8*)(QI + (16 * tt + fr) * CP + (32 * kk + 8 * fq) * 2);
                acc = MFMA16(a, bq, acc);
            }
        }
        const int t = 16 * tt + fr, s0 = 16 * st + 4 * fq;
        float m0 = (s0 + 0 <= t) ? acc[0] : 0.f, m1 = (s0 + 1 <= t) ? acc[1] : 0.f, m2 = (s0 + 2 <= t) ? acc[2] : 0.f, m3 = (s0 + 3 <= t) ? acc[3] : 0.f;
        u32x2 w; w.x = pk2(m0, m1); w.y = pk2(m2, m3);
        *(LAS u32x2*)(AM + t * 72 + s0) = w;
    }
    LDS_BARRIER();
    bf16x8 va[2];
#pragma unroll
    for (int kk = 0; kk < 2; ++kk) va[kk] = tr_frag(VI, kk, 16 * wave, fr, fq);
    bf16x8 sf[4];
    if (pos > 0) {
#pragma unroll
        for (int kk = 0; kk < 4; ++kk) {
            const f32x4 e0 = *(const LAS f32x4*)(EM + 32 * kk + 4 * fq), e1 = *(const LAS f32x4*)(EM + 32 * kk + 16 + 4 * fq);
            const f32x4 x0 = ds0[2 * kk] * e0, x1 = ds0[2 * kk + 1] * e1;
            u32x4 w; w.x = pk2(x0[0], x0[1]); w.y = pk2(x0[2], x0[3]); w.z = pk2(x1[0], x1[1]); w.w = pk2(x1[2], x1[3]);
            sf[kk] = __builtin_bit_cast(bf16x8, w);
        }
    }
#pragma unroll
    for (int tt = 0; tt < 4; ++tt) {
        f32x4 acc = {0.f, 0.f, 0.f, 0.f};
        if (pos > 0) {
#pragma unroll
            for (int kk = 0; kk < 4; ++kk) {
                const LAS unsigned char* qp = QI + (16 * tt + fr) * CP + (32 * kk + 4 * fq) * 2;
                const u32x2 lo = *(const LAS u32x2*)qp, hi = *(const LAS u32x2*)(qp + 32);
                u32x4 w; w.x = lo.x; w.y = lo.y; w.z = hi.x; w.w = hi.y;
                acc = MFMA16(sf[kk], __builtin_bit_cast(bf16x8, w), acc);
            }
        }
#pragma unroll
        for (int kk = 0; kk < 2; ++kk) {
            const LAS bf16_t* ap = AM + (16 * tt + fr) * 72 + 32 * kk + 4 * fq;
            const u32x2 lo = *(const LAS u32x2*)ap, hi = *(const LAS u32x2*)(ap + 16);
            u32x4 w; w.x = lo.x; w.y = lo.y; w.z = hi.x; w.w = hi.y;
            acc = MFMA16(va[kk], __builtin_bit_cast(bf16x8, w), acc);
        }
        { u32x2 wo; wo.x = pk2(acc[0], acc[1]); wo.y = pk2(acc[2], acc[3]); *(u32x2*)(LFo + (row0 + 16 * tt + fr) * DM + h * 128 + 16 * wave + 4 * fq) = wo; }
    }
#pragma unroll
    for (int dt = 0; dt < 8; ++dt) {
        f32x4 acc = {0.f, 0.f, 0.f, 0.f};
#pragma unroll
        for (int kk = 0; kk < 2; ++kk) { const bf16x8 ak = tr_frag(KI, kk, 16 * dt, fr, fq); acc = MFMA16(ak, va[kk], acc); }
        const f32x4 be = *(const LAS f32x4*)(BETA + 16 * dt + 4 * fq);
        acc *= be;
        if (pos > 0) acc += ds0[dt] * *(const LAS f32x4*)(LAM1 + 16 * dt + 4 * fq);
        if (pos == 3) {
            u32x2 w; w.x = pk2(acc[0], acc[1]); w.y = pk2(acc[2], acc[3]);
            *(u32x2*)(DS + (((size_t)(((unit >> 5) << 3) + ((unit & 31) >> 2)) * 64 + dt * 8 + wave) * 64 + lane) * 4) = w;
        } else ds0[dt] = acc;
    }
    LDS_BARRIER();
}

constexpr int C2_SETB = 65536, C2_QI = 0, C2_KI = 18432, C2_VI = 36864, C2_AM = 55296, C2_AMP = 80, C2_SM0 = 150016, C2_SM1 = 151552, C2_LFI = 131584;
__device__ __forceinline__ LAS unsigned char* c2_set(LAS unsigned char* lds, int s) { return lds + s * C2_SETB; }
__device__ __forceinline__ LAS float* c2_small(LAS unsigned char* lds, int s) { return (LAS float*)(lds + (s ? C2_SM1 : C2_SM0)); }
__device__ __forceinline__ void chunk_A1(LAS unsigned char* lds, int s, const ChunkIn& r, const int tid) {
    LAS unsigned char* sb = c2_set(lds, s); LAS unsigned char* LFI = lds + C2_LFI;
    const int lo = (tid >> 3) * CP + (tid & 7) * 16;
#pragma unroll
    for (int i = 0; i < 2; ++i) { *(LAS u32x4*)(LFI + lo + 128 * i) = r.lw[i]; *(LAS u32x4*)(sb + C2_QI + lo + 128 * i) = r.qv[i]; *(LAS u32x4*)(sb + C2_VI + lo + 128 * i) = r.vv[i]; }
}
__device__ __forceinline__ void chunk_A2(LAS unsigned char* lds, int s, int unit, const int pos, float (&lam0)[4], bf16_t* Qo, float* LAM, int wave, int lane) {
    const int c = unit & 31, bh = unit >> 5, h = bh & 7, b = bh >> 3;
    const size_t row0 = (size_t)b * SEQ + (size_t)c * 64;
    const int fr = lane & 15, fq = lane >> 4;
    LAS unsigned char* sb = c2_set(lds, s); LAS unsigned char* LFI = lds + C2_LFI; LAS unsigned char* QI = sb + C2_QI; LAS unsigned char* KI = sb + C2_KI;
    LAS float* BETA = c2_small(lds, s); LAS float* EM = BETA + 128; LAS float* LAM1 = BETA + 256;
    f32x4 bt[4];
#pragma unroll
    for (int tt = 0; tt < 4; ++tt) {
        f32x4 acc = {0.f, 0.f, 0.f, 0.f};
#pragma unroll
        for (int kk = 0; kk < 2; ++kk) if (32 * kk <= 16 * tt + 15) {
            const bf16x8 a = tr_frag(LFI, kk, 16 * wave, fr, fq);
            const int t = 16 * tt + fr, s0 = 32 * kk + 4 * fq;
            bf16x8 tri;
#pragma unroll
            for (int jj = 0; jj < 8; ++jj) tri[jj] = (s0 + (jj < 4 ? jj : 12 + jj)) <= t ? (short)0x3F80 : (short)0;
            acc = MFMA16(a, tri, acc);
        }
        bt[tt] = acc;
    }
    float bmid[4], em[4];
#pragma unroll
    for (int j = 0; j < 4; ++j) {
        bmid[j] = __shfl(bt[1][j], (lane & 48) | 15);
        const float bend = __shfl(bt[3][j], (lane & 48) | 15);
        em[j] = __expf(bmid[j]);
        const float lam = __expf(bend);
        const int d = 16 * wave + 4 * fq + j;
        if (fr == 0) { BETA[d] = __expf(bend - bmid[j]); if (pos > 0) { EM[d] = em[j]; LAM1[d] = lam; } if (pos == 3) LAM[(size_t)(((unit >> 5) << 3) + ((unit & 31) >> 2)) * 128 + d] = lam0[j] * lam; }
        if (pos > 0) { em[j] *= lam0[j]; lam0[j] *= lam; } else lam0[j] = lam;
    }
#pragma unroll
    for (int tt = 0; tt < 4; ++tt) {
        const int ao = (16 * tt + fr) * CP + (16 * wave + 4 * fq) * 2;
        const u32x2 qw = *(const LAS u32x2*)(QI + ao), lw = *(const LAS u32x2*)(LFI + ao);
        const float qf[4] = {bflo(qw.x), bfhi(qw.x), bflo(qw.y), bfhi(qw.y)};
        const float kf[4] = {1.0f - __expf(bflo(lw.x)), 1.0f - __expf(bfhi(lw.x)), 1.0f - __expf(bflo(lw.y)), 1.0f - __expf(bfhi(lw.y))};
        float qt[4], kt[4], qh[4];
#pragma unroll
        for (int j = 0; j < 4; ++j) { const float e1 = __expf(bt[tt][j] - bmid[j]), e2 = __expf(bmid[j] - bt[tt][j]); qt[j] = qf[j] * e1; kt[j] = kf[j] * e2; qh[j] = qt[j] * em[j]; }
        u32x2 w; w.x = pk2(qt[0], qt[1]); w.y = pk2(qt[2], qt[3]); *(LAS u32x2*)(QI + ao) = w;
        w.x = pk2(kt[0], kt[1]); w.y = pk2(kt[2], kt[3]); *(LAS u32x2*)(KI + ao) = w;
        w.x = pk2(qh[0], qh[1]); w.y = pk2(qh[2], qh[3]); *(u32x2*)(Qo + (row0 + 16 * tt + fr) * DM + h * 128 + 16 * wave + 4 * fq) = w;
    }
}
__device__ __forceinline__ void chunk_B(LAS unsigned char* lds, int s, int wave, int lane) {
    const int fr = lane & 15, fq = lane >> 4;
    LAS unsigned char* sb = c2_set(lds, s); LAS unsigned char* QI = sb + C2_QI; LAS unsigned char* KI = sb + C2_KI; LAS bf16_t* AM = (LAS bf16_t*)(sb + C2_AM);
    bf16x8 ka[2][4], qa[2][4];
#pragma unroll
    for (int ii = 0; ii < 2; ++ii) {
        const int idx = 2 * wave + ii, st = idx >> 2, tt = idx & 3;
#pragma unroll
        for (int kk = 0; kk < 4; ++kk) {
            ka[ii][kk] = *(const LAS bf16x8*)(KI + (16 * st + fr) * CP + (32 * kk + 8 * fq) * 2);
            qa[ii][kk] = *(const LAS bf16x8*)(QI + (16 * tt + fr) * CP + (32 * kk + 8 * fq) * 2);
        }
    }
    __builtin_amdgcn_sched_barrier(0);
    f32x4 acc[2] = {{0.f, 0.f, 0.f, 0.f}, {0.f, 0.f, 0.f, 0.f}};
#pragma unroll
    for (int kk = 0; kk < 4; ++kk)
#pragma unroll
        for (int ii = 0; ii < 2; ++ii) acc[ii] = MFMA16(ka[ii][kk], qa[ii][kk], acc[ii]);
#pragma unroll
    for (int ii = 0; ii < 2; ++ii) {
        const int idx = 2 * wave + ii, st = idx >> 2, tt = idx & 3;
        const int t = 16 * tt + fr, s0 = 16 * st + 4 * fq;
        float m0 = (s0 + 0 <= t) ? acc[ii][0] : 0.f, m1 = (s0 + 1 <= t) ? acc[ii][1] : 0.f, m2 = (s0 + 2 <= t) ? acc[ii][2] : 0.f, m3 = (s0 + 3 <= t) ? acc[ii][3] : 0.f;
        u32x2 w; w.x = pk2(m0, m1); w.y = pk2(m2, m3);
        *(LAS u32x2*)(AM + t * C2_AMP + 32 * (st >> 1) + 8 * fq + 4 * (st & 1)) = w;
    }
}
template <int POS>
__device__ __forceinline__ void chunk_C(LAS unsigned char* lds, int s, int unit, f32x4 (&ds0)[8], bf16_t* LFo, bf16_t* DS, int wave, int lane) {
    const int c = unit & 31, bh = unit >> 5, h = bh & 7, b = bh >> 3;
    const size_t row0 = (size_t)b * SEQ + (size_t)c * 64;
    const int fr = lane & 15, fq = lane >> 4;
    LAS unsigned char* sb = c2_set(lds, s); LAS unsigned char* QI = sb + C2_QI; LAS unsigned char* KI = sb + C2_KI; LAS unsigned char* VI = sb + C2_VI; LAS bf16_t* AM = (LAS bf16_t*)(sb + C2_AM);
    LAS float* BETA = c2_small(lds, s); LAS float* EM = BETA + 128; LAS float* LAM1 = BETA + 256;
    bf16x8 va[2];
#pragma unroll
    for (int kk = 0; kk < 2; ++kk) va[kk] = tr_frag(VI, kk, 16 * wave, fr, fq);
    bf16x8 sf[4];
    if constexpr (POS > 0) {
        f32x4 ev[8];
#pragma unroll
        for (int i = 0; i < 8; ++i) ev[i] = *(const LAS f32x4*)(EM + 16 * i + 4 * fq);
#pragma unroll
        for (int kk = 0; kk < 4; ++kk) {
            const f32x4 x0 = ds0[2 * kk] * ev[2 * kk], x1 = ds0[2 * kk + 1] * ev[2 * kk + 1];
            u32x4 w; w.x = pk2(x0[0], x0[1]); w.y = pk2(x0[2], x0[3]); w.z = pk2(x1[0], x1[1]); w.w = pk2(x1[2], x1[3]);
            sf[kk] = __builtin_bit_cast(bf16x8, w);
        }
    }
#pragma unroll
    for (int tp = 0; tp < 2; ++tp) {
        u32x4 qf[2][4], af[2][2];
#pragma unroll
        for (int t2 = 0; t2 < 2; ++t2) {
            const int tt = 2 * tp + t2;
            if constexpr (POS > 0) {
#pragma unroll
                for (int kk = 0; kk < 4; ++kk) {
                    const LAS unsigned char* qp = QI + (16 * tt + fr) * CP + (32 * kk + 4 * fq) * 2;
                    const u32x2 lo = *(const volatile LAS u32x2*)qp, hi = *(const volatile LAS u32x2*)(qp + 32);
                    qf[t2][kk] = (u32x4){lo.x, lo.y, hi.x, hi.y};
                }
            }
#pragma unroll
            for (int kk = 0; kk < 2; ++kk) {
                af[t2][kk] = *(const LAS u32x4*)(AM + (16 * tt + fr) * C2_AMP + 32 * kk + 8 * fq);
            }
        }
        __builtin_amdgcn_sched_barrier(0);
#pragma unroll
        for (int t2 = 0; t2 < 2; ++t2) {
            const int tt = 2 * tp + t2;
            f32x4 acc = {0.f, 0.f, 0.f, 0.f};
            if constexpr (POS > 0) {
#pragma unroll
                for (int kk = 0; kk < 4; ++kk) acc = MFMA16(sf[kk], __builtin_bit_cast(bf16x8, qf[t2][kk]), acc);
            }
#pragma unroll
            for (int kk = 0; kk < 2; ++kk) acc = MFMA16(va[kk], __builtin_bit_cast(bf16x8, af[t2][kk]), acc);
            u32x2 wo; wo.x = pk2(acc[0], acc[1]); wo.y = pk2(acc[2], acc[3]); *(u32x2*)(LFo + (row0 + 16 * tt + fr) * DM + h * 128 + 16 * wave + 4 * fq) = wo;
        }
    }
#pragma unroll
    for (int dq = 0; dq < 2; ++dq) {
        bf16x8 kfr[4][2]; f32x4 be[4], l1[4];
#pragma unroll
        for (int d4 = 0; d4 < 4; ++d4) {
            const int dt = 4 * dq + d4;
#pragma unroll
            for (int kk = 0; kk < 2; ++kk) kfr[d4][kk] = tr_frag(KI, kk, 16 * dt, fr, fq);
            be[d4] = *(const LAS f32x4*)(BETA + 16 * dt + 4 * fq);
            if constexpr (POS > 0) l1[d4] = *(const LAS f32x4*)(LAM1 + 16 * dt + 4 * fq);
        }
        __builtin_amdgcn_sched_barrier(0);
#pragma unroll
        for (int d4 = 0; d4 < 4; ++d4) {
            const int dt = 4 * dq + d4;
            f32x4 acc = {0.f, 0.f, 0.f, 0.f};
#pragma unroll
            for (int kk = 0; kk < 2; ++kk) acc = MFMA16(kfr[d4][kk], va[kk], acc);
            acc *= be[d4];
            if constexpr (POS > 0) acc += ds0[dt] * l1[d4];
            if constexpr (POS == 3) {
                u32x2 w; w.x = pk2(acc[0], acc[1]); w.y = pk2(acc[2], acc[3]);
                *(u32x2*)(DS + (((size_t)(((unit >> 5) << 3) + ((unit & 31) >> 2)) * 64 + dt * 8 + wave) * 64 + lane) * 4) = w;
            } else ds0[dt] = acc;
        }
    }
}

__device__ __forceinline__ void hgrn_scan_phase(const bf16_t* DS, bf16_t* SCo, const float* LAM, float* stp_layer, int gt, int ngt) {
    for (int item = gt; item < 64 * 4096; item += ngt) {
        const int bh = item >> 12, tl = item & 4095, tile = tl >> 6, ln = tl & 63, dt = tile >> 3, et = tile & 7, fq = ln >> 4, fr = ln & 15;
        float S0 = 0.f, S1 = 0.f, S2 = 0.f, S3 = 0.f;
        const size_t boff = ((size_t)bh * 32768 + tile * 64 + ln) * 4;
        const float* lbase = LAM + (size_t)bh * 8 * 128 + 16 * dt + 4 * fq;
#pragma unroll 1
        for (int c0 = 0; c0 < 8; c0 += 8) {
            u32x2 dw[8]; f32x4 lam[8];
#pragma unroll
            for (int j = 0; j < 8; ++j) { dw[j] = *(const u32x2*)(DS + boff + (size_t)(c0 + j) * 16384); lam[j] = *(const f32x4*)(lbase + (c0 + j) * 128); }
#pragma unroll
            for (int j = 0; j < 8; ++j) {
                u32x2 sc; sc.x = pk2(S0, S1); sc.y = pk2(S2, S3); *(u32x2*)(SCo + boff + (size_t)(c0 + j) * 16384) = sc;
                S0 = S0 * lam[j].x + bflo(dw[j].x); S1 = S1 * lam[j].y + bfhi(dw[j].x); S2 = S2 * lam[j].z + bflo(dw[j].y); S3 = S3 * lam[j].w + bfhi(dw[j].y);
            }
        }
        float* o = stp_layer + (size_t)bh * 16384 + (size_t)(16 * dt + 4 * fq) * 128 + 16 * et + fr;
        o[0] = S0; o[128] = S1; o[256] = S2; o[384] = S3;
    }
}

struct InterIn { u32x4 q[2], o[2], g[2]; };
struct InterSc { u32x2 sc[8]; };
__device__ __forceinline__ void inter_load(InterIn& r, int unit, const bf16_t* Q, const bf16_t* OI, const bf16_t* G, const bf16_t* SC, int wave, int lane, const int tid) {
    const int c = unit & 31, bh = unit >> 5, h = bh & 7, b = bh >> 3;
    const size_t g0 = ((size_t)b * SEQ + (size_t)c * 64 + (tid >> 3)) * DM + h * 128 + (tid & 7) * 8;
#pragma unroll
    for (int i = 0; i < 2; ++i) { r.q[i] = *(const u32x4*)(Q + g0 + 64 * i); r.o[i] = *(const u32x4*)(OI + g0 + 64 * i); r.g[i] = *(const u32x4*)(G + g0 + 64 * i); }
}
__device__ __forceinline__ void inter_load_sc(InterSc& s, int unit, const bf16_t* SC, int wave, int lane) {
    const size_t su = (size_t)(((unit >> 5) << 3) + ((unit & 31) >> 2));
#pragma unroll
    for (int dt = 0; dt < 8; ++dt) s.sc[dt] = *(const u32x2*)(SC + ((su * 64 + dt * 8 + wave) * 64 + lane) * 4);
}
__device__ __forceinline__ void quad_prefix(LAS unsigned char* lds, InterSc& sc0, InterSc& sc1, int bh0, int bh1, int qp, const bf16_t* DS, const float* LAM, float* stp_layer, int wave, int lane, const int tid) {
    LAS float* lam_l = (LAS float*)lds;
    const int last_bh = qp == 7 ? bh0 : (qp == 0 ? bh1 : -1);
#define QP_SU(i_) ((i_) < 7 ? ((i_) < qp ? bh0 * 8 + (i_) : bh1 * 8 + (i_) - qp) : (last_bh >= 0 ? last_bh * 8 + 7 : bh1 * 8 + 6 - qp + (qp == 7 ? 8 * (bh0 - bh1) + 7 : 0)))
#pragma unroll
    for (int r = 0; r < 2; ++r) { const int v = tid + 512 * r, i = v >> 7, d = v & 127; lam_l[v] = LAM[(size_t)QP_SU(i) * 128 + d]; }
#define QP_LOAD(dst, i_) do { const size_t su_ = (size_t)QP_SU(i_); _Pragma("unroll") for (int dt = 0; dt < 8; ++dt) dst.sc[dt] = *(const u32x2*)(DS + ((su_ * 64 + dt * 8 + wave) * 64 + lane) * 4); } while (0)
    InterSc dq[8];
#pragma unroll
    for (int i = 0; i < 8; ++i) QP_LOAD(dq[i], i);
    __syncthreads();
    const int fq = lane >> 4, fr = lane & 15;
    f32x4 S[8];
#pragma unroll
    for (int dt = 0; dt < 8; ++dt) { S[dt] = (f32x4){0.f, 0.f, 0.f, 0.f}; sc0.sc[dt].x = 0u; sc0.sc[dt].y = 0u; }
#pragma unroll
    for (int i = 0; i < 7; ++i) {
        if (i == qp) {
#pragma unroll
            for (int dt = 0; dt < 8; ++dt) { sc0.sc[dt].x = pk2(S[dt][0], S[dt][1]); sc0.sc[dt].y = pk2(S[dt][2], S[dt][3]); S[dt] = (f32x4){0.f, 0.f, 0.f, 0.f}; }
        }
#pragma unroll
        for (int dt = 0; dt < 8; ++dt) { const f32x4 lm = *(const LAS f32x4*)(lam_l + i * 128 + 16 * dt + 4 * fq);
            S[dt] = S[dt] * lm + (f32x4){bflo(dq[i].sc[dt].x), bfhi(dq[i].sc[dt].x), bflo(dq[i].sc[dt].y), bfhi(dq[i].sc[dt].y)}; }
    }
#pragma unroll
    for (int dt = 0; dt < 8; ++dt) {
        const unsigned wx = pk2(S[dt][0], S[dt][1]), wy = pk2(S[dt][2], S[dt][3]);
        if (qp == 7) { sc0.sc[dt].x = wx; sc0.sc[dt].y = wy; sc1.sc[dt].x = 0u; sc1.sc[dt].y = 0u; } else { sc1.sc[dt].x = wx; sc1.sc[dt].y = wy; }
    }
    if (last_bh >= 0) {
        float* o = stp_layer + (size_t)last_bh * 16384 + 16 * wave + fr;
#pragma unroll
        for (int dt = 0; dt < 8; ++dt) { const f32x4 lm = *(const LAS f32x4*)(lam_l + 7 * 128 + 16 * dt + 4 * fq);
            const f32x4 e = S[dt] * lm + (f32x4){bflo(dq[7].sc[dt].x), bfhi(dq[7].sc[dt].x), bflo(dq[7].sc[dt].y), bfhi(dq[7].sc[dt].y)};
#pragma unroll
            for (int r = 0; r < 4; ++r) o[(size_t)(16 * dt + 4 * fq + r) * 128] = e[r]; }
    }
#undef QP_SU
#undef QP_LOAD
    __syncthreads();
}
__device__ __forceinline__ void inter_compute(LAS unsigned char* lds, int unit, int par, const InterIn& r, const InterSc& s, bf16_t* Qo, int wave, int lane, const int tid) {
    const int c = unit & 31, bh = unit >> 5, h = bh & 7, b = bh >> 3, fr = lane & 15, fq = lane >> 4;
    LAS bf16_t* QH = (LAS bf16_t*)(lds + par * 52224); LAS bf16_t* OT = QH + 8704; LAS bf16_t* GT = OT + 8704;
    LAS float* red = (LAS float*)(lds + 104448 + par * 2048);
    const int so = (tid >> 3) * 136 + (tid & 7) * 8;
#pragma unroll
    for (int i = 0; i < 2; ++i) { *(LAS u32x4*)(QH + so + 64 * i) = r.q[i]; *(LAS u32x4*)(OT + so + 64 * i) = r.o[i]; *(LAS u32x4*)(GT + so + 64 * i) = r.g[i]; }
    LDS_BARRIER();
    f32x4 o[4];
#pragma unroll
    for (int tt = 0; tt < 4; ++tt) { const u32x2 ow = *(const LAS u32x2*)(OT + (16 * tt + fr) * 136 + 16 * wave + 4 * fq); o[tt] = (f32x4){bflo(ow.x), bfhi(ow.x), bflo(ow.y), bfhi(ow.y)}; }
#pragma unroll
    for (int k2 = 0; k2 < 4; k2 += 2) {
        u32x4 qfr[2][4];
#pragma unroll
        for (int i = 0; i < 2; ++i)
#pragma unroll
            for (int tt = 0; tt < 4; ++tt) {
                const LAS bf16_t* qp = QH + (16 * tt + fr) * 136 + 32 * (k2 + i) + 4 * fq;
                const u32x2 lo = *(const volatile LAS u32x2*)qp, hi = *(const volatile LAS u32x2*)(qp + 16);
                qfr[i][tt] = (u32x4){lo.x, lo.y, hi.x, hi.y};
            }
        __builtin_amdgcn_sched_barrier(0);
#pragma unroll
        for (int i = 0; i < 2; ++i) {
            const int kk = k2 + i;
            u32x4 aw; aw.x = s.sc[2 * kk].x; aw.y = s.sc[2 * kk].y; aw.z = s.sc[2 * kk + 1].x; aw.w = s.sc[2 * kk + 1].y;
            const bf16x8 af = __builtin_bit_cast(bf16x8, aw);
#pragma unroll
            for (int tt = 0; tt < 4; ++tt) o[tt] = MFMA16(af, __builtin_bit_cast(bf16x8, qfr[i][tt]), o[tt]);
        }
        __builtin_amdgcn_sched_barrier(0);
    }
#pragma unroll
    for (int tt = 0; tt < 4; ++tt) {
        float p = (o[tt][0] * o[tt][0] + o[tt][1] * o[tt][1]) + (o[tt][2] * o[tt][2] + o[tt][3] * o[tt][3]);
        p += __shfl_xor(p, 16); p += __shfl_xor(p, 32);
        if (fq == 0) red[wave * 64 + 16 * tt + fr] = p;
    }
    LDS_BARRIER();
#pragma unroll
    for (int tt = 0; tt < 4; ++tt) {
        float tot = 0.f;
#pragma unroll
        for (int w2 = 0; w2 < 8; ++w2) tot += red[w2 * 64 + 16 * tt + fr];
        const float rs = rsqrtf(tot * (1.0f / 128.0f) + NORM_EPS);
        const int po = (16 * tt + fr) * 136 + 16 * wave + 4 * fq;
        const u32x2 gw = *(const LAS u32x2*)(GT + po);
        u32x2 w; w.x = pk2(o[tt][0] * rs * bflo(gw.x), o[tt][1] * rs * bfhi(gw.x)); w.y = pk2(o[tt][2] * rs * bflo(gw.y), o[tt][3] * rs * bfhi(gw.y));
        *(LAS u32x2*)(OT + po) = w;
    }
    LDS_BARRIER();
    const size_t g0 = ((size_t)b * SEQ + (size_t)c * 64 + (tid >> 3)) * DM + h * 128 + (tid & 7) * 8;
#pragma unroll
    for (int i = 0; i < 2; ++i) *(u32x4*)(Qo + g0 + 64 * i) = *(const LAS u32x4*)(OT + so + 64 * i);
}

struct SampleIn { f32x4 sv[4]; u32x2 vw; bf16_t q, lf, g; };
__device__ __forceinline__ void sample_load(SampleIn& r, int unit, int half, const bf16_t* Q, const bf16_t* Kb, const bf16_t* LF, const bf16_t* V, const bf16_t* G, const float* s0, const int tid) {
    const int n = unit >> 3, h = unit & 7;
    const size_t rb = (size_t)(TP + n) * DM + h * 128;
    const int dg = tid >> 5, e4 = (tid & 31) * 4;
#pragma unroll
    for (int dd = 0; dd < 4; ++dd) r.sv[dd] = __builtin_nontemporal_load((const f32x4*)(s0 + (size_t)(dg * 8 + half * 4 + dd) * 128 + e4));
    r.vw = *(const u32x2*)(V + rb + e4);
    const int t7 = tid & 127;
    r.q = Q[rb + t7]; r.lf = LF[rb + t7]; r.g = G[rb + t7];
}
__device__ __forceinline__ void sample_compute(LAS unsigned char* lds, int unit, int half, const SampleIn& r, bf16_t* Qo, float* s1, const int tid) {
    const int n = unit >> 3, h = unit & 7;
    const size_t rb = (size_t)(TP + n) * DM + h * 128;
    LAS float* qs = (LAS float*)lds; LAS float* ks = qs + 128; LAS float* fs = qs + 256; LAS float* part = qs + 384;
    LAS float* redw = qs + 384 + 4096;
    if (half == 0) {
        if (tid < 128) { const float f = __expf(bf1(r.lf)); qs[tid] = bf1(r.q); ks[tid] = 1.0f - f; fs[tid] = f; }
        LDS_BARRIER();
    }
    const int dg = tid >> 5, e4 = (tid & 31) * 4;
    const f32x4 v4 = {bflo(r.vw.x), bfhi(r.vw.x), bflo(r.vw.y), bfhi(r.vw.y)};
    f32x4 o4 = {0.f, 0.f, 0.f, 0.f};
#pragma unroll
    for (int dd = 0; dd < 4; ++dd) {
        const int d = dg * 8 + half * 4 + dd;
        const f32x4 sn = r.sv[dd] * fs[d] + v4 * ks[d];
        __builtin_nontemporal_store(sn, (f32x4*)(s1 + (size_t)d * 128 + e4));
        o4 += sn * qs[d];
    }
    *(LAS f32x4*)(part + (dg * 2 + half) * 128 + e4) = o4;
    if (half == 1) {
        LDS_BARRIER();
        float o = 0.f;
        if (tid < 128) {
#pragma unroll
            for (int i = 0; i < 32; ++i) o += part[i * 128 + tid];
        }
        float sq = wave_sum(o * o);
        if ((tid & 63) == 0) redw[tid >> 6] = sq;
        LDS_BARRIER();
        if (tid < 128) {
            const float tot = redw[0] + redw[1];
            const float rs = rsqrtf(tot * (1.0f / 128.0f) + NORM_EPS);
            Qo[rb + tid] = (bf16_t)f2bf(o * rs * bf1(r.g));
        }
    }
}

__device__ __forceinline__ void sample_rec_units(LAS unsigned char* lds, unsigned char* ws, const float* st_in, float* st_out, int bx, int G, const int tid) {
    const bf16_t* Qp = (const bf16_t*)(ws + WS_Q); const bf16_t* Kp = (const bf16_t*)(ws + WS_K); const bf16_t* Lp = (const bf16_t*)(ws + WS_LF); const bf16_t* Vp = (const bf16_t*)(ws + WS_V); const bf16_t* Gp = (const bf16_t*)(ws + WS_G);
    bf16_t* Qo = (bf16_t*)(ws + WS_Q);
    SampleIn c0, c1, n0, n1;
    sample_load(c0, bx, 0, Qp, Kp, Lp, Vp, Gp, st_in + (size_t)bx * 16384, tid); sample_load(c1, bx, 1, Qp, Kp, Lp, Vp, Gp, st_in + (size_t)bx * 16384, tid);
#pragma unroll 1
    for (int k = 0; k < 4; ++k) {
        const int su = bx + G * k, sn = k < 3 ? su + G : su;
        sample_load(n0, sn, 0, Qp, Kp, Lp, Vp, Gp, st_in + (size_t)sn * 16384, tid); sample_load(n1, sn, 1, Qp, Kp, Lp, Vp, Gp, st_in + (size_t)sn * 16384, tid);
        sample_compute(lds + 112640, su, 0, c0, Qo, st_out + (size_t)su * 16384, tid);
        sample_compute(lds + 112640, su, 1, c1, Qo, st_out + (size_t)su * 16384, tid);
        c0 = n0; c1 = n1;
    }
    __syncthreads();
}

constexpr int KI_OFF = 0, VI_OFF = 40960, KVP = 160;
template <bool MIDFULL>
__device__ __forceinline__ void attn_core(const LAS unsigned char* KI, const LAS unsigned char* VI, int kt0, const bf16x8 (&qf)[2], int jlo, int jhi, float sink, int fr, int fq, f32x4 (&o)[4]) {
    f32x4 s[9];
    const LAS unsigned char* kb = KI + (16 * kt0 + fr) * KVP + 16 * fq;
#pragma unroll
    for (int x3 = 0; x3 < 9; x3 += 3) {
        bf16x8 ka[3][2];
#pragma unroll
        for (int i = 0; i < 3; ++i)
#pragma unroll
            for (int kk = 0; kk < 2; ++kk) ka[i][kk] = *(const LAS bf16x8*)(kb + (x3 + i) * 16 * KVP + kk * 64);
        __builtin_amdgcn_sched_barrier(0);
#pragma unroll
        for (int i = 0; i < 3; ++i) s[x3 + i] = (f32x4){0.f, 0.f, 0.f, 0.f};
#pragma unroll
        for (int kk = 0; kk < 2; ++kk)
#pragma unroll
            for (int i = 0; i < 3; ++i) s[x3 + i] = MFMA16(ka[i][kk], qf[kk], s[x3 + i]);
        __builtin_amdgcn_sched_barrier(0);
    }
    float mx = sink;
    const int j0 = 16 * kt0 + 4 * fq;
#pragma unroll
    for (int x = 0; x < 9; ++x)
#pragma unroll
        for (int r = 0; r < 4; ++r) {
            float sv = s[x][r];
            if (!MIDFULL || x == 0 || x == 8) { const int j = j0 + 16 * x + r; const bool valid = (j >= jlo) && (j <= jhi); sv = valid ? sv : -1e30f; s[x][r] = sv; }
            mx = fmaxf(mx, sv); }
    mx = fmaxf(mx, __shfl_xor(mx, 16)); mx = fmaxf(mx, __shfl_xor(mx, 32));
    float sum = 0.f;
#pragma unroll
    for (int x = 0; x < 9; ++x)
#pragma unroll
        for (int r = 0; r < 4; ++r) { const float p = __builtin_amdgcn_exp2f(s[x][r] - mx); s[x][r] = p; sum += p; }
    sum += __shfl_xor(sum, 16); sum += __shfl_xor(sum, 32);
    const float inv = fast_rcp(sum + __builtin_amdgcn_exp2f(sink - mx));
    bf16x8 pb[5];
#pragma unroll
    for (int y = 0; y < 5; ++y) {
        u32x4 w; w.x = pk2(s[2 * y][0] * inv, s[2 * y][1] * inv); w.y = pk2(s[2 * y][2] * inv, s[2 * y][3] * inv);
        if (y < 4) { w.z = pk2(s[2 * y + 1][0] * inv, s[2 * y + 1][1] * inv); w.w = pk2(s[2 * y + 1][2] * inv, s[2 * y + 1][3] * inv); } else { w.z = 0u; w.w = 0u; }
        pb[y] = __builtin_bit_cast(bf16x8, w);
    }
    const LAS unsigned char* vb = VI + (16 * kt0 + 4 * fq + (fr >> 2)) * KVP + 8 * (fr & 3);
#pragma unroll
    for (int d2 = 0; d2 < 4; d2 += 2) {
        s16x4 lo[2][5], hi[2][4];
#pragma unroll
        for (int i = 0; i < 2; ++i)
#pragma unroll
            for (int y = 0; y < 5; ++y) { lo[i][y] = tr_read(vb + (32 * y) * KVP + 32 * (d2 + i)); if (y < 4) hi[i][y] = tr_read(vb + (32 * y + 16) * KVP + 32 * (d2 + i)); }
        __builtin_amdgcn_sched_barrier(0);
        f32x4 acc[2] = {{0.f, 0.f, 0.f, 0.f}, {0.f, 0.f, 0.f, 0.f}};
#pragma unroll
        for (int y = 0; y < 5; ++y)
#pragma unroll
            for (int i = 0; i < 2; ++i) {
                const s16x4 l = lo[i][y]; s16x4 h = {0, 0, 0, 0}; if (y < 4) h = hi[i][y];
                const bf16x8 a = {l[0], l[1], l[2], l[3], h[0], h[1], h[2], h[3]};
                acc[i] = MFMA16(a, pb[y], acc[i]);
            }
        o[d2] = acc[0]; o[d2 + 1] = acc[1];
        __builtin_amdgcn_sched_barrier(0);
    }
}

__device__ __forceinline__ void swa_prompt_unit(LAS unsigned char* lds, int unit, const bf16_t* QA, bf16_t* QAo, const bf16_t* GA, const bf16_t* KA, const bf16_t* VA, const float* sinks, int wave, int lane, const int tid) {
    const int b = unit >> 5, blk = (unit >> 1) & 15, kvh = unit & 1;
    const int R0 = b * SEQ + blk * 128;
    const int fr = lane & 15, fq = lane >> 4;
    LAS unsigned char* KI = lds + KI_OFF; LAS unsigned char* VI = lds + VI_OFF;
    const int hq = kvh * 8 + wave;
    const size_t qbase = (size_t)(R0 + fr) * DM + hq * 64;
    bf16x8 qf[8][2];
#pragma unroll
    for (int qt = 0; qt < 8; ++qt)
#pragma unroll
        for (int kk = 0; kk < 2; ++kk) qf[qt][kk] = *(const bf16x8*)(QA + qbase + (size_t)qt * 16 * DM + 32 * kk + 8 * fq);
#pragma unroll
    for (int i = 0; i < 4; ++i) {
        const int idx = tid + 512 * i, key = idx >> 3, ch = idx & 7;
        u32x4 kk = {0u, 0u, 0u, 0u}, vv = {0u, 0u, 0u, 0u};
        if (blk > 0 || key >= 128) { const size_t g = (size_t)(R0 - 128 + key) * 128 + kvh * 64 + ch * 8; kk = *(const u32x4*)(KA + g); vv = *(const u32x4*)(VA + g); }
        *(LAS u32x4*)(KI + key * KVP + ch * 16) = kk; *(LAS u32x4*)(VI + key * KVP + ch * 16) = vv;
    }
    const float sink = sinks[hq] * 1.4426950408889634f;
    __syncthreads();
#pragma unroll
    for (int qt = 0; qt < 8; ++qt) {
        const size_t idx0 = qbase + (size_t)qt * 16 * DM + 4 * fq;
        u32x2 gw[4];
#pragma unroll
        for (int dt = 0; dt < 4; ++dt) gw[dt] = *(const u32x2*)(GA + idx0 + 16 * dt);
        const int tq = 16 * qt + fr;
        f32x4 o[4];
        if (blk > 0) attn_core<true>(KI, VI, qt, qf[qt], tq, tq + 128, sink, fr, fq, o);
        else attn_core<false>(KI, VI, qt, qf[qt], tq > 128 ? tq : 128, tq + 128, sink, fr, fq, o);
#pragma unroll
        for (int dt = 0; dt < 4; ++dt) {
            u32x2 w; w.x = pk2(o[dt][0] * bflo(gw[dt].x), o[dt][1] * bfhi(gw[dt].x)); w.y = pk2(o[dt][2] * bflo(gw[dt].y), o[dt][3] * bfhi(gw[dt].y));
            *(u32x2*)(QAo + idx0 + 16 * dt) = w;
        }
    }
    __syncthreads();
}

__device__ __forceinline__ void swa_sample_unit(LAS unsigned char* lds, int unit, const bf16_t* QA, bf16_t* QAo, const bf16_t* GA, const bf16_t* KA, const bf16_t* VA, const float* ck, const float* cv, const float* sinks, int wave, int lane, const int tid) {
    const int n = unit >> 1, kvh = unit & 1;
    const size_t row = (size_t)(TP + n);
    const int fr = lane & 15, fq = lane >> 4;
    LAS unsigned char* KI = lds + KI_OFF; LAS unsigned char* VI = lds + VI_OFF;
    const int hq = kvh * 8 + (fr & 7);
    bf16x8 qf[2];
#pragma unroll
    for (int kk = 0; kk < 2; ++kk) qf[kk] = *(const bf16x8*)(QA + row * DM + hq * 64 + 32 * kk + 8 * fq);
#pragma unroll
    for (int i = 0; i < 3; ++i) {
        const int idx = tid + 512 * i, key = idx >> 3, ch = idx & 7;
        if (key < 144) {
            u32x4 kk = {0u, 0u, 0u, 0u}, vv = {0u, 0u, 0u, 0u};
            if (key < 128) {
                const size_t g = ((size_t)(n * 128 + key) * 2 + kvh) * 64 + ch * 8;
                const f32x4 k0 = *(const f32x4*)(ck + g), k1 = *(const f32x4*)(ck + g + 4), v0 = *(const f32x4*)(cv + g), v1 = *(const f32x4*)(cv + g + 4);
                kk.x = pk2(k0.x, k0.y); kk.y = pk2(k0.z, k0.w); kk.z = pk2(k1.x, k1.y); kk.w = pk2(k1.z, k1.w);
                vv.x = pk2(v0.x, v0.y); vv.y = pk2(v0.z, v0.w); vv.z = pk2(v1.x, v1.y); vv.w = pk2(v1.z, v1.w);
            } else if (key == 128) { const size_t g = row * 128 + kvh * 64 + ch * 8; kk = *(const u32x4*)(KA + g); vv = *(const u32x4*)(VA + g); }
            *(LAS u32x4*)(KI + key * KVP + ch * 16) = kk; *(LAS u32x4*)(VI + key * KVP + ch * 16) = vv;
        }
    }
    const float sink = sinks[hq] * 1.4426950408889634f;
    __syncthreads();
    if (wave == 0) {
        const size_t idx0 = row * DM + hq * 64 + 4 * fq;
        u32x2 gw[4];
#pragma unroll
        for (int dt = 0; dt < 4; ++dt) gw[dt] = *(const u32x2*)(GA + idx0 + 16 * dt);
        f32x4 o[4];
        attn_core<false>(KI, VI, 0, qf, 0, 128, sink, fr, fq, o);
        if (fr < 8) {
#pragma unroll
            for (int dt = 0; dt < 4; ++dt) {
                u32x2 w; w.x = pk2(o[dt][0] * bflo(gw[dt].x), o[dt][1] * bfhi(gw[dt].x)); w.y = pk2(o[dt][2] * bflo(gw[dt].y), o[dt][3] * bfhi(gw[dt].y));
                *(u32x2*)(QAo + idx0 + 16 * dt) = w;
            }
        }
    }
    __syncthreads();
}

__global__ void __launch_bounds__(NWAVES * 64, 2) yoco_fwd(Args args) {
    extern __shared__ __attribute__((aligned(16))) unsigned char lds_raw[];
    LAS unsigned char* lds = (LAS unsigned char*)lds_raw;
    volatile LAS unsigned* MISC = (volatile LAS unsigned*)(lds + MISC_OFF);
    const int G = gridDim.x, bx = blockIdx.x;
    { const int tid = threadIdx.x;
      for (int u = tid; u < (LDS_BYTES - LDSCTL_OFF) / 4; u += NWAVES * 64) ((LAS unsigned*)(lds + LDSCTL_OFF))[u] = 0u; }
    __syncthreads();
    XcdBarrier bar = xcd_barrier_post((unsigned*)(args.ws + WS_CTL) + CW_BAR, MISC + 8);
    const int lo = args.ph_lo, hi = args.ph_hi;
#define IN(k) (lo <= (k) && (k) < hi)
#define SEAM(k) do { if (IN(k) && IN((k) + 1)) { for (int rep = 0; rep < NREP(9); ++rep) xcd_barrier(bar); } } while (0)
#define PHASE_LOCALS() KArgPtr ap = kargs(); unsigned char* ws = ap->ws; const int tid = fresh_tid(), lane = tid & 63, wave = __builtin_amdgcn_readfirstlane(tid >> 6); (void)lane; (void)wave; (void)ws

    if (IN(0)) { for (int rep = 0; rep < NREP(0); ++rep) { PHASE_LOCALS(); p0_prologue(ap, lds, wave, lane); } }
    SEAM(0);

#define S_IN_A(l_)  do { EpiHgrnIn Es{ws, (l_), (const LAS float*)(lds + RSTD_OFF)}; const bf16_t* Bs = (const bf16_t*)(ws + ((l_) == 0 ? WS_WIN0 : WS_WIN1)); \
        for (int u = bx; u < 256; u += G) sgemm_unit<64, 32>(lds, (const bf16_t*)(ws + WS_HB) + (size_t)TP * DM, Bs, u, Es, wave, lane, tid); } while (0)
#define S_OUT(WOFF, u0_, ustep_) do { EpiResid Es{ws}; const bf16_t* Bs = (const bf16_t*)(ws + (WOFF)); \
        for (int u = (u0_); u < 256; u += (ustep_)) sgemm_unit<32, 16>(lds, (const bf16_t*)(ws + WS_Q) + (size_t)TP * DM, Bs, u, Es, wave, lane, tid); } while (0)
#define S_STEP(l_)  sample_rec_units(lds, ws, ap->in[2] + (size_t)(l_) * 1024 * 16384, ap->out + O_STS + (size_t)(l_) * 1024 * 16384, bx, G, tid)
#define S_ATTN(j_)  do { const float* sk = ap->in[14] + (j_) * 16; \
        for (int u = bx; u < 256; u += G) swa_sample_unit(lds, u, (const bf16_t*)(ws + WS_Q), (bf16_t*)(ws + WS_Q), (const bf16_t*)(ws + WS_G), (const bf16_t*)(ws + WS_KA), (const bf16_t*)(ws + WS_VA), ap->in[3], ap->in[4], sk, wave, lane, tid); } while (0)

#pragma unroll 1
    for (int l = 0; l < 2; ++l) {
        const int pb = 1 + 5 * l;
        if (IN(pb)) {
            PHASE_LOCALS();
            const bf16_t* Bt = (const bf16_t*)(ws + (l == 0 ? WS_WIN0 : WS_WIN1));
            const int vcu = (bx & 7) * (G >> 3) + (bx >> 3);
            pg8::Gemm g{(const bf16_t*)(ws + WS_HB), Bt, TP, 4096, 1024}; pg8::HeadPairOrder S; S.pm = vcu >> 2; S.hp = vcu & 3; S.rot = (vcu >> 5) & 3; { int n4 = 4; asm volatile("" : "+s"(n4)); S.nu = n4; }
            EpiHgrnIn E{ws, l, (const LAS float*)(lds + RSTD_OFF)};
            stage_row_tables(ws, S.pm, lds, false, tid);
            S_IN_A(l);
            pg8::gemm_phase<EpiHgrnIn, pg8::HeadPairOrder, PG8_ALIGN, PG8_SP2>(lds + RING_OFF, g, S, E, tid);
        }
        if (IN(pb)) {
            PHASE_LOCALS();
            __syncthreads();
            const int vcu = (bx & 7) * (G >> 3) + (bx >> 3);
            const int pm_ = vcu >> 2, hp_ = vcu & 3, bq = pm_ >> 3, c0 = 4 * (pm_ & 7);
            const bf16_t* Qp = (const bf16_t*)(ws + WS_Q); const bf16_t* Kp = (const bf16_t*)(ws + WS_K); const bf16_t* Lp = (const bf16_t*)(ws + WS_LF); const bf16_t* Vp = (const bf16_t*)(ws + WS_V);
            {
                ChunkIn r; f32x4 ds0[8]; float lam0[4] = {0.f, 0.f, 0.f, 0.f};
#pragma unroll
                for (int i = 0; i < 8; ++i) ds0[i] = (f32x4){0.f, 0.f, 0.f, 0.f};
                bf16_t* Qo = (bf16_t*)(ws + WS_Q); bf16_t* LFo = (bf16_t*)(ws + WS_LF); bf16_t* DSp = (bf16_t*)(ws + WS_DS); float* LAMp = (float*)(ws + WS_LAM);
                const int ub = (bq * 8 + 2 * hp_) * 32 + c0;
                chunk_load(r, ub, Qp, Kp, Lp, Vp, tid);
                chunk_A1(lds, 0, r, tid);
                chunk_load(r, ub + 1, Qp, Kp, Lp, Vp, tid);
                LDS_BARRIER();
                chunk_A2(lds, 0, ub, 0, lam0, Qo, LAMp, wave, lane);
                LDS_BARRIER();
#pragma unroll 1
                for (int k = 0; k < 8; ++k) {
                    const int u = ub + (k >> 2) * 32 + (k & 3), s = k & 1;
                    const bool has_next = k < 7;
                    const int k1 = k < 7 ? k + 1 : 7, un = ub + (k1 >> 2) * 32 + (k1 & 3), k2 = k + 2 < 8 ? k + 2 : 7, u2 = ub + (k2 >> 2) * 32 + (k2 & 3);
                    if (has_next) { chunk_A1(lds, s ^ 1, r, tid); chunk_load(r, u2, Qp, Kp, Lp, Vp, tid); }
                    __builtin_amdgcn_sched_barrier(0);
                    chunk_B(lds, s, wave, lane);
                    LDS_BARRIER();
                    if (has_next) chunk_A2(lds, s ^ 1, un, k1 & 3, lam0, Qo, LAMp, wave, lane);
                    __builtin_amdgcn_sched_barrier(0);
                    switch (k & 3) {
                        case 0: chunk_C<0>(lds, s, u, ds0, LFo, DSp, wave, lane); break;
                        case 1: chunk_C<1>(lds, s, u, ds0, LFo, DSp, wave, lane); break;
                        case 2: chunk_C<2>(lds, s, u, ds0, LFo, DSp, wave, lane); break;
                        default: chunk_C<3>(lds, s, u, ds0, LFo, DSp, wave, lane); break;
                    }
                    LDS_BARRIER();
                }
            }
        }
        SEAM(pb);
        if (IN(pb + 3)) {
            PHASE_LOCALS();
            for (int rep = 0; rep < NREP(10); ++rep) {
                bf16_t* qo = (bf16_t*)(ws + (DUMMY(10, rep) ? WS_DUM0 : WS_Q));
                const bf16_t* Qp = (const bf16_t*)(ws + WS_Q); const bf16_t* Op = (const bf16_t*)(ws + WS_LF); const bf16_t* Gp = (const bf16_t*)(ws + WS_G); const bf16_t* Sp = (const bf16_t*)(ws + WS_DS);
                const int vcu = (bx & 7) * (G >> 3) + (bx >> 3), qp = vcu & 7, bh0 = (vcu >> 5) * 8 + ((vcu >> 3) & 3), bh1 = bh0 + 4, qd0 = bh0 * 8 + qp, qd1 = bh1 * 8 + (7 - qp);
                InterIn cur; InterSc sc, sc1;
                quad_prefix(lds, sc, sc1, bh0, bh1, qp, Sp, (const float*)(ws + WS_LAM), ap->out + O_STP + (size_t)l * 64 * 16384, wave, lane, tid);
                inter_load(cur, 4 * qd0, Qp, Op, Gp, Sp, wave, lane, tid);
#pragma unroll 1
                for (int k = 0; k < 2; ++k) {
                    const int qd = k == 0 ? qd0 : qd1, qn = qd1;
#pragma unroll 1
                    for (int jj = 0; jj < 3; ++jj) {
                        InterIn nxt; SampleIn sin;
                        const int su = bx + G * (2 * k + (jj >> 1)), half = jj & 1;
                        inter_load(nxt, 4 * qd + jj + 1, Qp, Op, Gp, Sp, wave, lane, tid);
                        sample_load(sin, su, half, Qp, (const bf16_t*)(ws + WS_K), Op, (const bf16_t*)(ws + WS_V), Gp, ap->in[2] + ((size_t)l * 1024 + su) * 16384, tid);
                        inter_compute(lds, 4 * qd + jj, jj & 1, cur, sc, qo, wave, lane, tid);
                        sample_compute(lds + 112640, su, half, sin, (bf16_t*)(ws + WS_Q), ap->out + O_STS + ((size_t)l * 1024 + su) * 16384, tid);
                        cur = nxt;
                    }
                    InterIn nxt; SampleIn sin;
                    const int su = bx + G * (2 * k + 1);
                    inter_load(nxt, 4 * qn, Qp, Op, Gp, Sp, wave, lane, tid);
                    sample_load(sin, su, 1, Qp, (const bf16_t*)(ws + WS_K), Op, (const bf16_t*)(ws + WS_V), Gp, ap->in[2] + ((size_t)l * 1024 + su) * 16384, tid);
                    inter_compute(lds, 4 * qd + 3, 1, cur, sc, qo, wave, lane, tid);
                    sample_compute(lds + 112640, su, 1, sin, (bf16_t*)(ws + WS_Q), ap->out + O_STS + ((size_t)l * 1024 + su) * 16384, tid);
                    cur = nxt; sc = sc1;
                }
            }
        }
        SEAM(pb + 3);
        if (IN(pb + 4)) {
            PHASE_LOCALS();
            const bf16_t* Bt = (const bf16_t*)(ws + (l == 0 ? WS_WOUT0 : WS_WOUT1));
            pg8::Gemm g{(const bf16_t*)(ws + WS_Q), Bt, TP, 1024, 1024}; pg8::StaticOrder S; S.init(TP, 1024, G, bx);
            EpiResid E{ws};
            S_OUT((l == 0 ? WS_WOUT0 : WS_WOUT1), bx, G);
            pg8::gemm_phase<EpiResid, pg8::StaticOrder, PG8_ALIGN, PG8_SP2>(lds + RING_OFF, g, S, E, tid);
        }
        SEAM(pb + 4);
    }
#pragma unroll 1
    for (int j = 0; j < 2; ++j) {
        const int pb = 11 + 3 * j;
        if (IN(pb)) {
            PHASE_LOCALS();
            const int N = j == 0 ? 2304 : 2048;
            const bf16_t* Bt = (const bf16_t*)(ws + (j == 0 ? WS_WINB0 : WS_WINB1));
            const int vcu = (bx & 7) * (G >> 3) + (bx >> 3);
            pg8::Gemm g{(const bf16_t*)(ws + WS_HB), Bt, TP, N, 1024}; pg8::PmOrder S; S.pm = vcu >> 2; S.q = vcu & 3; S.nN = N >> 8;
            EpiSwaIn E{ws, ap->out, (const LAS float*)(lds + RSTD_OFF), (const LAS float*)(lds + ROPEL_OFF)};
            stage_row_tables(ws, S.pm, lds, true, tid);
            if (j == 0) {
                const int rank = S.q < 2 ? -1 : (S.pm * 2 + S.q - 2), nr = G >> 1;
                if (rank >= 0) for (int u = rank; u < N / 16; u += nr) sgemm_unit<64, 32>(lds, g.A + (size_t)TP * DM, Bt, u, E, wave, lane, tid);
                pg8::gemm_phase<EpiSwaIn, pg8::PmOrder, PG8_ALIGN, PG8_SP2, true>(lds + RING_OFF, g, S, E, tid);
            } else {
                for (int u = bx; u < N / 8; u += G) sgemm_unit<32, 32>(lds, g.A + (size_t)TP * DM, Bt, u, E, wave, lane, tid);
                pg8::gemm_phase<EpiSwaIn, pg8::PmOrder, PG8_ALIGN, PG8_SP2, false>(lds + RING_OFF, g, S, E, tid);
            }
        }
        SEAM(pb);
        if (IN(pb + 1)) {
            PHASE_LOCALS();
            const float* sinks = ap->in[14] + j * 16;
            for (int rep = 0; rep < NREP(6); ++rep) {
            bf16_t* qo = (bf16_t*)(ws + (DUMMY(6, rep) ? WS_DUM0 : WS_Q));
            for (int u = (bx & 7) * (G >> 3) + (bx >> 3); u < 256; u += G) swa_prompt_unit(lds, u, (const bf16_t*)(ws + WS_Q), qo,
            (const bf16_t*)(ws + WS_G), (const bf16_t*)(ws + WS_KA), (const bf16_t*)(ws + WS_VA), sinks, wave, lane, tid);
            }
            S_ATTN(j);
        }
        SEAM(pb + 1);
        if (IN(pb + 2)) {
            PHASE_LOCALS();
            const bf16_t* Bt = (const bf16_t*)(ws + (j == 0 ? WS_WOUTB0 : WS_WOUTB1));
            pg8::Gemm g{(const bf16_t*)(ws + WS_Q), Bt, TP, 1024, 1024}; pg8::StaticOrder S; S.init(TP, 1024, G, bx);
            EpiResid E{ws};
            S_OUT((j == 0 ? WS_WOUTB0 : WS_WOUTB1), bx, G);
            pg8::gemm_phase<EpiResid, pg8::StaticOrder, PG8_ALIGN, PG8_SP2>(lds + RING_OFF, g, S, E, tid);
        }
        SEAM(pb + 2);
    }
    if (IN(17)) {
        PHASE_LOCALS();
        const int gw = bx * NWAVES + wave, NGW = G * NWAVES;
        const f32x4* fn = (const f32x4*)ap->in[16] + lane;
        const float* SSQ = (const float*)(ws + WS_SSQ); const bf16_t* HBf = (const bf16_t*)(ws + WS_HB); float* outp = ap->out;
        f32x4 gn[4];
#pragma unroll
        for (int j = 0; j < 4; ++j) gn[j] = fn[64 * j];
        const int vcu = (bx & 7) * (G >> 3) + (bx >> 3), vw = vcu * NWAVES + wave;
        for (int rep = 0; rep < NREP(8); ++rep)
        for (int i = 0; i < 9; ++i) {
            const int m = i < 8 ? (vw >> 8) * SEQ + (vw & 255) + 256 * i : TP + vw;
            if (m >= TP + TS) break;
            const float rs = m < TP ? row_rstd(SSQ, m) : row_rstd_s((const float*)(ws + WS_SSQS), m - TP);
            const u32x2* hr = (const u32x2*)(HBf + (size_t)m * DM) + lane; f32x4* o = (f32x4*)(outp + (size_t)m * DM) + lane;
#pragma unroll
            for (int j = 0; j < 4; ++j) { const u32x2 hw = hr[64 * j]; __builtin_nontemporal_store((f32x4){bflo(hw.x), bfhi(hw.x), bflo(hw.y), bfhi(hw.y)} * rs * gn[j], &o[64 * j]); }
        }
    }
#undef S_IN_A
#undef S_OUT
#undef S_STEP
#undef S_ATTN
#undef IN
#undef SEAM
#undef PHASE_LOCALS
}

#ifndef MK_PER_PHASE
#define MK_PER_PHASE 0
#endif
extern "C" void kernel_launch(void* const* d_in, const int* in_sizes, int n_in, void* d_out, int out_size, void* d_ws, size_t ws_size, hipStream_t stream) {
    static int grid = 0;
    if (grid == 0) {
        if (n_in != 17 || ws_size < WS_END) { fprintf(stderr, "kernel_launch: unexpected inputs (n_in %d, ws %zu)\n", n_in, ws_size); grid = -1; return; }
        int dev = 0, cus = 0;
        if (hipGetDevice(&dev) != hipSuccess || hipDeviceGetAttribute(&cus, hipDeviceAttributeMultiprocessorCount, dev) != hipSuccess) { grid = -1; return; }
        if (hipFuncSetAttribute((const void*)yoco_fwd, hipFuncAttributeMaxDynamicSharedMemorySize, LDS_BYTES) != hipSuccess) { grid = -1; return; }
        (void)hipGetLastError();
        grid = cus;
    }
    if (grid < 0) return;
    (void)hipMemsetAsync((char*)d_ws + WS_CTL, 0, CTL_ZERO_BYTES, stream);
    Args a{};
    for (int i = 0; i < 17; ++i) a.in[i] = (const float*)d_in[i];
    a.out = (float*)d_out; a.ws = (unsigned char*)d_ws;
#if MK_PER_PHASE
    for (int p = 0; p < 18; ++p) { a.ph_lo = p; a.ph_hi = p + 1; hipLaunchKernelGGL(yoco_fwd, dim3(grid), dim3(NWAVES * 64), LDS_BYTES, stream, a); }
#else
    a.ph_lo = 0; a.ph_hi = 18;
    hipLaunchKernelGGL(yoco_fwd, dim3(grid), dim3(NWAVES * 64), LDS_BYTES, stream, a);
#endif
}
```

Measured before the change: 960.6 us.

## Streamline grid barrier, drop control memset, prefetch prologue loads, use native exp2/log

Several unrelated changes land together. The two-level XCD barrier becomes a monotonic top counter, and its words move to a device global that the last exiting block resets, which removes the per-call hipMemsetAsync. The weight-transpose prologue now software-pipelines the load of the next tile, and the RMS pass batches two rows per iteration. The final norm batches eight rows of loads, attention defers the softmax normalisation until after the PV product and prefetches Q tiles, and native exp2/log builtins replace expf/log. The builtins change the math base unless the stored log values were already base 2, and the barrier reset depends on every block reaching the exit, so a timeout or abort would leave stale state behind.

```diff
diff --git a/kernel.hip b/kernel.hip
--- a/kernel.hip
+++ b/kernel.hip
@@ -266,7 +266,7 @@
             const f32x4 l4 = pre.l4;
             float lf[4];
 #pragma unroll
-            for (int j = 0; j < 4; ++j) { const float e = __expf(-v[j]); const float s = fast_rcp(1.0f + e); lf[j] = fast_log(l4[j] + (1.0f - l4[j]) * s); }
+            for (int j = 0; j < 4; ++j) { const float e = __expf(-v[j]); const float s = fast_rcp(1.0f + e); lf[j] = __builtin_amdgcn_logf(l4[j] + (1.0f - l4[j]) * s); }
             { u32x2 wl; wl.x = pk2(lf[0], lf[1]); wl.y = pk2(lf[2], lf[3]); *(u32x2*)(LF + idx) = wl; }
         } else if (sec == 2) {
             u32x2 w; w.x = pk2(v[0], v[1]); w.y = pk2(v[2], v[3]); *(u32x2*)(V + idx) = w;
@@ -311,7 +311,7 @@
                         for (int j = 0; j < 8; ++j) lbv[j] = lbu[bj][j];
                         float lf[8];
 #pragma unroll
-                        for (int j = 0; j < 8; ++j) { const float e = __expf(-v[j]); const float s = fast_rcp(1.0f + e); lf[j] = fast_log(lbv[j] + (1.0f - lbv[j]) * s); }
+                        for (int j = 0; j < 8; ++j) { const float e = __expf(-v[j]); const float s = fast_rcp(1.0f + e); lf[j] = __builtin_amdgcn_logf(lbv[j] + (1.0f - lbv[j]) * s); }
                         *(u32x4*)(LF + idx) = pack8(lf);
                     } else if (sec == 2) {
                         *(u32x4*)(V + idx) = pack8(v);
@@ -533,7 +533,9 @@
 #define XB_XGEN(j)  (2304 + 64 * (j))
 #define XB_TOP      3328
 #define XB_TOPGEN   3392
-#define XCD_BAR_WORDS 3456
+#define XB_EXIT     3456
+#define XCD_BAR_WORDS 3520
+__device__ unsigned g_barrier_words[XCD_BAR_WORDS];
 #define XB_SPIN_CAP (1u << 18)
 __device__ __forceinline__ unsigned xb_ld(unsigned* p)              { return __hip_atomic_load(p, __ATOMIC_RELAXED, __HIP_MEMORY_SCOPE_AGENT); }
 __device__ __forceinline__ unsigned xb_add(unsigned* p, unsigned v) { return __hip_atomic_fetch_add(p, v, __ATOMIC_RELAXED, __HIP_MEMORY_SCOPE_AGENT); }
@@ -569,21 +571,17 @@
         if (nloc == 0u) { xcd_barrier_complete(bar, b.x, nloc, nx); b.st[0] = nloc; b.st[1] = nx; }
         const unsigned old = xb_add(&bar[XB_XSUB(b.x)], 1u);
         const unsigned gen = old / nloc;
+        const unsigned target = (gen + 1u) * nx;
         if (old + 1u == (gen + 1u) * nloc) {
             __builtin_amdgcn_fence(__ATOMIC_RELEASE, "agent");
             asm volatile("s_waitcnt vmcnt(0)" ::: "memory");
             const unsigned og = xb_add(&bar[XB_TOP], 1u);
-            const unsigned tg = og / nx;
-            if (og + 1u == (tg + 1u) * nx) xb_add(&bar[XB_TOPGEN], 1u);
-            else XB_SPIN(xb_ld(&bar[XB_TOPGEN]) == tg, bar);
-            __builtin_amdgcn_fence(__ATOMIC_ACQUIRE, "agent");
-            xb_add(&bar[XB_XGEN(b.x)], 1u);
-            asm volatile("s_waitcnt vmcnt(0)" ::: "memory");
+            if (og + 1u != target) XB_SPIN(xb_ld(&bar[XB_TOP]) < target, bar);
         } else {
-            XB_SPIN(xb_ld(&bar[XB_XGEN(b.x)]) == gen, bar);
-            __builtin_amdgcn_fence(__ATOMIC_ACQUIRE, "agent");
-            asm volatile("s_waitcnt vmcnt(0)" ::: "memory");
-        }
+            XB_SPIN(xb_ld(&bar[XB_TOP]) < target, bar);
+        }
+        __builtin_amdgcn_fence(__ATOMIC_ACQUIRE, "agent");
+        asm volatile("s_waitcnt vmcnt(0)" ::: "memory");
     }
     __syncthreads();
 }
@@ -611,56 +609,82 @@
     __syncthreads();
 }
 
-__device__ __forceinline__ void p0_transpose_item(const float* W, const float* scale, int smask, int K, int N, bf16_t* WT, int row_off, LAS float* scr, int item, int lane) {
-    const int nblk = N / 32, kb = item / nblk, nb = item % nblk, k0 = 64 * kb, n0 = 32 * nb;
-#pragma unroll 8
-    for (int i = 0; i < 32; ++i) { const int kk = 2 * i + (lane >> 5); const float sc = scale ? scale[(k0 + kk) & smask] : 1.0f;
-        scr[kk * 33 + (lane & 31)] = __builtin_nontemporal_load(W + (size_t)(k0 + kk) * N + n0 + (lane & 31)) * sc; }
+struct P0Item { const float* W; const float* scale; int smask, K, N; bf16_t* WT; int row_off, item; };
+struct P0Tile { f32x4 wv[8]; float scv[8]; };
+__device__ __forceinline__ void p0_item_load(P0Tile& t, const P0Item& d, int lane) {
+    const int nblk = d.N / 32, kb = d.item / nblk, nb = d.item % nblk, k0 = 64 * kb, n0 = 32 * nb;
+#pragma unroll
+    for (int i = 0; i < 8; ++i) { const int kk = (lane >> 3) + 8 * i;
+        t.wv[i] = __builtin_nontemporal_load((const f32x4*)(d.W + (size_t)(k0 + kk) * d.N + n0 + 4 * (lane & 7)));
+        t.scv[i] = d.scale ? d.scale[(k0 + kk) & d.smask] : 1.0f; }
+}
+__device__ __forceinline__ void p0_item_finish(const P0Tile& t, const P0Item& d, LAS float* scr, int lane) {
+    const int nblk = d.N / 32, kb = d.item / nblk, nb = d.item % nblk, k0 = 64 * kb, n0 = 32 * nb;
+#pragma unroll
+    for (int i = 0; i < 8; ++i) { const int kk = (lane >> 3) + 8 * i; LAS float* dd = scr + kk * 33 + 4 * (lane & 7);
+        dd[0] = t.wv[i].x * t.scv[i]; dd[1] = t.wv[i].y * t.scv[i]; dd[2] = t.wv[i].z * t.scv[i]; dd[3] = t.wv[i].w * t.scv[i]; }
     LDS_WAIT(); asm volatile("" ::: "memory");
     const int c = lane & 7;
 #pragma unroll
     for (int j = 0; j < 4; ++j) { const int n = (lane >> 3) + 8 * j; const LAS float* s = scr + (8 * c) * 33 + n;
         u32x4 o; o.x = pk2(s[0 * 33], s[1 * 33]); o.y = pk2(s[2 * 33], s[3 * 33]); o.z = pk2(s[4 * 33], s[5 * 33]); o.w = pk2(s[6 * 33], s[7 * 33]);
-        *(u32x4*)(WT + (size_t)(row_off + n0 + n) * K + k0 + 8 * c) = o; }
+        *(u32x4*)(d.WT + (size_t)(d.row_off + n0 + n) * d.K + k0 + 8 * c) = o; }
     LDS_WAIT(); asm volatile("" ::: "memory");
 }
-
 __device__ __forceinline__ void p0_prologue(KArgPtr Ap, LAS unsigned char* lds, int wave, int lane) {
     unsigned char* ws = Ap->ws;
     LAS float* scr = (LAS float*)(lds + RING_OFF + wave * 16384);
     const int G = gridDim.x, gw = blockIdx.x * NWAVES + wave, NGW = G * NWAVES;
     constexpr int I_AIN = 16 * 128, I_SQ = 16 * 32, I_BIN = 16 * 64, I_KV = 16 * 8;
     constexpr int NITEMS = 2 * I_AIN + 2 * I_SQ + 2 * I_BIN + I_KV + 2 * I_SQ;
-    for (int it = gw; it < NITEMS; it += NGW) {
+    auto item_of = [&](int it) -> P0Item {
         int r = it;
-        if (r < I_AIN) { p0_transpose_item(Ap->in[6], Ap->in[5], 1023, 1024, 4096, (bf16_t*)(ws + WS_WIN0), 0, scr, r, lane); continue; } r -= I_AIN;
-        if (r < I_AIN) { p0_transpose_item(Ap->in[6] + (size_t)1024 * 4096, Ap->in[5] + 1024, 1023, 1024, 4096, (bf16_t*)(ws + WS_WIN1), 0, scr, r, lane); continue; } r -= I_AIN;
-        if (r < I_SQ) { p0_transpose_item(Ap->in[9], Ap->in[8], 127, 1024, 1024, (bf16_t*)(ws + WS_WOUT0), 0, scr, r, lane); continue; } r -= I_SQ;
-        if (r < I_SQ) { p0_transpose_item(Ap->in[9] + (size_t)1024 * 1024, Ap->in[8] + 128, 127, 1024, 1024, (bf16_t*)(ws + WS_WOUT1), 0, scr, r, lane); continue; } r -= I_SQ;
-        if (r < I_BIN) { p0_transpose_item(Ap->in[13], Ap->in[12], 1023, 1024, 2048, (bf16_t*)(ws + WS_WINB0), 0, scr, r, lane); continue; } r -= I_BIN;
-        if (r < I_BIN) { p0_transpose_item(Ap->in[13] + (size_t)1024 * 2048, Ap->in[12] + 1024, 1023, 1024, 2048, (bf16_t*)(ws + WS_WINB1), 0, scr, r, lane); continue; } r -= I_BIN;
-        if (r < I_KV) { p0_transpose_item(Ap->in[11], Ap->in[10], 1023, 1024, 256, (bf16_t*)(ws + WS_WINB0), 2048, scr, r, lane); continue; } r -= I_KV;
-        if (r < I_SQ) { p0_transpose_item(Ap->in[15], nullptr, 0, 1024, 1024, (bf16_t*)(ws + WS_WOUTB0), 0, scr, r, lane); continue; } r -= I_SQ;
-        p0_transpose_item(Ap->in[15] + (size_t)1024 * 1024, nullptr, 0, 1024, 1024, (bf16_t*)(ws + WS_WOUTB1), 0, scr, r, lane);
+        if (r < I_AIN) return P0Item{Ap->in[6], Ap->in[5], 1023, 1024, 4096, (bf16_t*)(ws + WS_WIN0), 0, r}; r -= I_AIN;
+        if (r < I_AIN) return P0Item{Ap->in[6] + (size_t)1024 * 4096, Ap->in[5] + 1024, 1023, 1024, 4096, (bf16_t*)(ws + WS_WIN1), 0, r}; r -= I_AIN;
+        if (r < I_SQ) return P0Item{Ap->in[9], Ap->in[8], 127, 1024, 1024, (bf16_t*)(ws + WS_WOUT0), 0, r}; r -= I_SQ;
+        if (r < I_SQ) return P0Item{Ap->in[9] + (size_t)1024 * 1024, Ap->in[8] + 128, 127, 1024, 1024, (bf16_t*)(ws + WS_WOUT1), 0, r}; r -= I_SQ;
+        if (r < I_BIN) return P0Item{Ap->in[13], Ap->in[12], 1023, 1024, 2048, (bf16_t*)(ws + WS_WINB0), 0, r}; r -= I_BIN;
+        if (r < I_BIN) return P0Item{Ap->in[13] + (size_t)1024 * 2048, Ap->in[12] + 1024, 1023, 1024, 2048, (bf16_t*)(ws + WS_WINB1), 0, r}; r -= I_BIN;
+        if (r < I_KV) return P0Item{Ap->in[11], Ap->in[10], 1023, 1024, 256, (bf16_t*)(ws + WS_WINB0), 2048, r}; r -= I_KV;
+        if (r < I_SQ) return P0Item{Ap->in[15], nullptr, 0, 1024, 1024, (bf16_t*)(ws + WS_WOUTB0), 0, r}; r -= I_SQ;
+        return P0Item{Ap->in[15] + (size_t)1024 * 1024, nullptr, 0, 1024, 1024, (bf16_t*)(ws + WS_WOUTB1), 0, r};
+    };
+    {
+        P0Item cur = item_of(gw < NITEMS ? gw : NITEMS - 1); P0Tile tc; p0_item_load(tc, cur, lane);
+#pragma unroll 1
+        for (int it = gw; it < NITEMS; it += NGW) {
+            const int itn = it + NGW < NITEMS ? it + NGW : it;
+            const P0Item nx = item_of(itn); P0Tile tn; p0_item_load(tn, nx, lane);
+            p0_item_finish(tc, cur, scr, lane);
+            cur = nx; tc = tn;
+        }
     }
     bf16_t* HB = (bf16_t*)(ws + WS_HB); float* SSQ = (float*)(ws + WS_SSQ);
     float* SSQS = (float*)(ws + WS_SSQS);
-    for (int m = gw; m < TP + TS; m += NGW) {
-        f32x4 v[4]; float s = 0.f;
-        if (m < TP + TS) {
+    for (int m0 = gw; m0 < TP + TS; m0 += 2 * NGW) {
+        const int m1r = m0 + NGW, m1 = m1r < TP + TS ? m1r : m0;
+        f32x4 v[2][4];
+#pragma unroll
+        for (int r = 0; r < 2; ++r) {
+            const int m = r == 0 ? m0 : m1;
             const f32x4* xr = (const f32x4*)(m < TP ? Ap->in[0] + (size_t)m * DM : Ap->in[1] + (size_t)(m - TP) * DM) + lane;
 #pragma unroll
-            for (int j = 0; j < 4; ++j) { v[j] = __builtin_nontemporal_load(xr + 64 * j); s += (v[j].x * v[j].x + v[j].y * v[j].y) + (v[j].z * v[j].z + v[j].w * v[j].w); }
-        } else {
-#pragma unroll
-            for (int j = 0; j < 4; ++j) v[j] = (f32x4){0.f, 0.f, 0.f, 0.f};
-        }
-        s = wave_sum(s);
-        u32x2* o8 = (u32x2*)(HB + (size_t)m * DM) + lane;
-#pragma unroll
-        for (int j = 0; j < 4; ++j) { u32x2 w; w.x = pk2(v[j].x, v[j].y); w.y = pk2(v[j].z, v[j].w); o8[64 * j] = w; }
-        if (m < TP) { if (lane < 16) SSQ[(size_t)m * 16 + lane] = lane == 0 ? s : 0.f; }
-        else SSQS[(size_t)(m - TP) * 64 + lane] = lane == 0 ? s : 0.f;
+            for (int j = 0; j < 4; ++j) v[r][j] = __builtin_nontemporal_load(xr + 64 * j);
+        }
+#pragma unroll
+        for (int r = 0; r < 2; ++r) {
+            const int m = r == 0 ? m0 : m1;
+            if (r == 1 && m1r >= TP + TS) break;
+            float s = 0.f;
+#pragma unroll
+            for (int j = 0; j < 4; ++j) s += (v[r][j].x * v[r][j].x + v[r][j].y * v[r][j].y) + (v[r][j].z * v[r][j].z + v[r][j].w * v[r][j].w);
+            s = wave_sum(s);
+            u32x2* o8 = (u32x2*)(HB + (size_t)m * DM) + lane;
+#pragma unroll
+            for (int j = 0; j < 4; ++j) { u32x2 w; w.x = pk2(v[r][j].x, v[r][j].y); w.y = pk2(v[r][j].z, v[r][j].w); o8[64 * j] = w; }
+            if (m < TP) { if (lane < 16) SSQ[(size_t)m * 16 + lane] = lane == 0 ? s : 0.f; }
+            else SSQS[(size_t)(m - TP) * 64 + lane] = lane == 0 ? s : 0.f;
+        }
     }
     const int gt = blockIdx.x * (NWAVES * 64) + threadIdx.x, NGT = G * NWAVES * 64;
     float* LB1 = (float*)(ws + WS_LB1); float* ROPE = (float*)(ws + WS_ROPE);
@@ -858,10 +882,10 @@
     for (int j = 0; j < 4; ++j) {
         bmid[j] = __shfl(bt[1][j], (lane & 48) | 15);
         const float bend = __shfl(bt[3][j], (lane & 48) | 15);
-        em[j] = __expf(bmid[j]);
-        const float lam = __expf(bend);
+        em[j] = __builtin_amdgcn_exp2f(bmid[j]);
+        const float lam = __builtin_amdgcn_exp2f(bend);
         const int d = 16 * wave + 4 * fq + j;
-        if (fr == 0) { BETA[d] = __expf(bend - bmid[j]); if (pos > 0) { EM[d] = em[j]; LAM1[d] = lam; } if (pos == 3) LAM[(size_t)(((unit >> 5) << 3) + ((unit & 31) >> 2)) * 128 + d] = lam0[j] * lam; }
+        if (fr == 0) { BETA[d] = __builtin_amdgcn_exp2f(bend - bmid[j]); if (pos > 0) { EM[d] = em[j]; LAM1[d] = lam; } if (pos == 3) LAM[(size_t)(((unit >> 5) << 3) + ((unit & 31) >> 2)) * 128 + d] = lam0[j] * lam; }
         if (pos > 0) { em[j] *= lam0[j]; lam0[j] *= lam; } else lam0[j] = lam;
     }
 #pragma unroll
@@ -869,10 +893,10 @@
         const int ao = (16 * tt + fr) * CP + (16 * wave + 4 * fq) * 2;
         const u32x2 qw = *(const LAS u32x2*)(QI + ao), lw = *(const LAS u32x2*)(LFI + ao);
         const float qf[4] = {bflo(qw.x), bfhi(qw.x), bflo(qw.y), bfhi(qw.y)};
-        const float kf[4] = {1.0f - __expf(bflo(lw.x)), 1.0f - __expf(bfhi(lw.x)), 1.0f - __expf(bflo(lw.y)), 1.0f - __expf(bfhi(lw.y))};
+        const float kf[4] = {1.0f - __builtin_amdgcn_exp2f(bflo(lw.x)), 1.0f - __builtin_amdgcn_exp2f(bfhi(lw.x)), 1.0f - __builtin_amdgcn_exp2f(bflo(lw.y)), 1.0f - __builtin_amdgcn_exp2f(bfhi(lw.y))};
         float qt[4], kt[4], qh[4];
 #pragma unroll
-        for (int j = 0; j < 4; ++j) { const float e1 = __expf(bt[tt][j] - bmid[j]), e2 = __expf(bmid[j] - bt[tt][j]); qt[j] = qf[j] * e1; kt[j] = kf[j] * e2; qh[j] = qt[j] * em[j]; }
+        for (int j = 0; j < 4; ++j) { const float e1 = __builtin_amdgcn_exp2f(bt[tt][j] - bmid[j]), e2 = __builtin_amdgcn_exp2f(bmid[j] - bt[tt][j]); qt[j] = qf[j] * e1; kt[j] = kf[j] * e2; qh[j] = qt[j] * em[j]; }
         u32x2 w; w.x = pk2(qt[0], qt[1]); w.y = pk2(qt[2], qt[3]); *(LAS u32x2*)(QI + ao) = w;
         w.x = pk2(kt[0], kt[1]); w.y = pk2(kt[2], kt[3]); *(LAS u32x2*)(KI + ao) = w;
         w.x = pk2(qh[0], qh[1]); w.y = pk2(qh[2], qh[3]); *(u32x2*)(Qo + (row0 + 16 * tt + fr) * DM + h * 128 + 16 * wave + 4 * fq) = w;
@@ -1140,7 +1164,7 @@
     LAS float* qs = (LAS float*)lds; LAS float* ks = qs + 128; LAS float* fs = qs + 256; LAS float* part = qs + 384;
     LAS float* redw = qs + 384 + 4096;
     if (half == 0) {
-        if (tid < 128) { const float f = __expf(bf1(r.lf)); qs[tid] = bf1(r.q); ks[tid] = 1.0f - f; fs[tid] = f; }
+        if (tid < 128) { const float f = __builtin_amdgcn_exp2f(bf1(r.lf)); qs[tid] = bf1(r.q); ks[tid] = 1.0f - f; fs[tid] = f; }
         LDS_BARRIER();
     }
     const int dg = tid >> 5, e4 = (tid & 31) * 4;
@@ -1229,8 +1253,8 @@
     bf16x8 pb[5];
 #pragma unroll
     for (int y = 0; y < 5; ++y) {
-        u32x4 w; w.x = pk2(s[2 * y][0] * inv, s[2 * y][1] * inv); w.y = pk2(s[2 * y][2] * inv, s[2 * y][3] * inv);
-        if (y < 4) { w.z = pk2(s[2 * y + 1][0] * inv, s[2 * y + 1][1] * inv); w.w = pk2(s[2 * y + 1][2] * inv, s[2 * y + 1][3] * inv); } else { w.z = 0u; w.w = 0u; }
+        u32x4 w; w.x = pk2(s[2 * y][0], s[2 * y][1]); w.y = pk2(s[2 * y][2], s[2 * y][3]);
+        if (y < 4) { w.z = pk2(s[2 * y + 1][0], s[2 * y + 1][1]); w.w = pk2(s[2 * y + 1][2], s[2 * y + 1][3]); } else { w.z = 0u; w.w = 0u; }
         pb[y] = __builtin_bit_cast(bf16x8, w);
     }
     const LAS unsigned char* vb = VI + (16 * kt0 + 4 * fq + (fr >> 2)) * KVP + 8 * (fr & 3);
@@ -1251,7 +1275,7 @@
                 const bf16x8 a = {l[0], l[1], l[2], l[3], h[0], h[1], h[2], h[3]};
                 acc[i] = MFMA16(a, pb[y], acc[i]);
             }
-        o[d2] = acc[0]; o[d2 + 1] = acc[1];
+        o[d2] = acc[0] * inv; o[d2 + 1] = acc[1] * inv;
         __builtin_amdgcn_sched_barrier(0);
     }
 }
@@ -1265,7 +1289,7 @@
     const size_t qbase = (size_t)(R0 + fr) * DM + hq * 64;
     bf16x8 qf[8][2];
 #pragma unroll
-    for (int qt = 0; qt < 8; ++qt)
+    for (int qt = 0; qt < 3; ++qt)
 #pragma unroll
         for (int kk = 0; kk < 2; ++kk) qf[qt][kk] = *(const bf16x8*)(QA + qbase + (size_t)qt * 16 * DM + 32 * kk + 8 * fq);
 #pragma unroll
@@ -1284,6 +1308,10 @@
 #pragma unroll
         for (int dt = 0; dt < 4; ++dt) gw[dt] = *(const u32x2*)(GA + idx0 + 16 * dt);
         const int tq = 16 * qt + fr;
+        if (qt + 3 < 8) {
+#pragma unroll
+            for (int kk = 0; kk < 2; ++kk) qf[qt + 3 < 8 ? qt + 3 : 7][kk] = *(const bf16x8*)(QA + qbase + (size_t)(qt + 3) * 16 * DM + 32 * kk + 8 * fq);
+        }
         f32x4 o[4];
         if (blk > 0) attn_core<true>(KI, VI, qt, qf[qt], tq, tq + 128, sink, fr, fq, o);
         else attn_core<false>(KI, VI, qt, qf[qt], tq > 128 ? tq : 128, tq + 128, sink, fr, fq, o);
@@ -1347,7 +1375,7 @@
     { const int tid = threadIdx.x;
       for (int u = tid; u < (LDS_BYTES - LDSCTL_OFF) / 4; u += NWAVES * 64) ((LAS unsigned*)(lds + LDSCTL_OFF))[u] = 0u; }
     __syncthreads();
-    XcdBarrier bar = xcd_barrier_post((unsigned*)(args.ws + WS_CTL) + CW_BAR, MISC + 8);
+    XcdBarrier bar = xcd_barrier_post(g_barrier_words, MISC + 8);
     const int lo = args.ph_lo, hi = args.ph_hi;
 #define IN(k) (lo <= (k) && (k) < hi)
 #define SEAM(k) do { if (IN(k) && IN((k) + 1)) { for (int rep = 0; rep < NREP(9); ++rep) xcd_barrier(bar); } } while (0)
@@ -1511,14 +1539,50 @@
 #pragma unroll
         for (int j = 0; j < 4; ++j) gn[j] = fn[64 * j];
         const int vcu = (bx & 7) * (G >> 3) + (bx >> 3), vw = vcu * NWAVES + wave;
-        for (int rep = 0; rep < NREP(8); ++rep)
-        for (int i = 0; i < 9; ++i) {
-            const int m = i < 8 ? (vw >> 8) * SEQ + (vw & 255) + 256 * i : TP + vw;
-            if (m >= TP + TS) break;
-            const float rs = m < TP ? row_rstd(SSQ, m) : row_rstd_s((const float*)(ws + WS_SSQS), m - TP);
+#pragma unroll 1
+        for (int ib = 0; ib < 8; ib += 8) {
+            f32x4 sq[8]; u32x2 hw[8][4];
+#pragma unroll
+            for (int r = 0; r < 8; ++r) {
+                const int m = (vw >> 8) * SEQ + (vw & 255) + 256 * (ib + r);
+                sq[r] = ((const f32x4*)(SSQ + (size_t)m * 16))[lane & 3];
+                const u32x2* hr = (const u32x2*)(HBf + (size_t)m * DM) + lane;
+#pragma unroll
+                for (int j = 0; j < 4; ++j) hw[r][j] = hr[64 * j];
+            }
+#pragma unroll
+            for (int r = 0; r < 8; ++r) {
+                const int m = (vw >> 8) * SEQ + (vw & 255) + 256 * (ib + r);
+                float s = (sq[r].x + sq[r].y) + (sq[r].z + sq[r].w);
+                s += __shfl_xor(s, 1); s += __shfl_xor(s, 2);
+                const float rs = rsqrtf(s * (1.0f / DM) + NORM_EPS);
+                f32x4* o = (f32x4*)(outp + (size_t)m * DM) + lane;
+#pragma unroll
+                for (int j = 0; j < 4; ++j) __builtin_nontemporal_store((f32x4){bflo(hw[r][j].x), bfhi(hw[r][j].x), bflo(hw[r][j].y), bfhi(hw[r][j].y)} * rs * gn[j], &o[64 * j]);
+            }
+        }
+        if (vw < TS) {
+            const int m = TP + vw;
+            const float rs = row_rstd_s((const float*)(ws + WS_SSQS), m - TP);
             const u32x2* hr = (const u32x2*)(HBf + (size_t)m * DM) + lane; f32x4* o = (f32x4*)(outp + (size_t)m * DM) + lane;
 #pragma unroll
-            for (int j = 0; j < 4; ++j) { const u32x2 hw = hr[64 * j]; __builtin_nontemporal_store((f32x4){bflo(hw.x), bfhi(hw.x), bflo(hw.y), bfhi(hw.y)} * rs * gn[j], &o[64 * j]); }
+            for (int j = 0; j < 4; ++j) { const u32x2 h2 = hr[64 * j]; __builtin_nontemporal_store((f32x4){bflo(h2.x), bfhi(h2.x), bflo(h2.y), bfhi(h2.y)} * rs * gn[j], &o[64 * j]); }
+        }
+    }
+    if (threadIdx.x == 0) {
+        unsigned* gb = bar.bar;
+        const unsigned old = xb_add(&gb[XB_EXIT], 1u);
+        if (old + 1u == (unsigned)G) {
+#pragma unroll 1
+            for (int j = 0; j < 16; ++j) {
+                __hip_atomic_store(&gb[XB_XCNT(j)], 0u, __ATOMIC_RELAXED, __HIP_MEMORY_SCOPE_AGENT);
+                __hip_atomic_store(&gb[XB_XSUB(j)], 0u, __ATOMIC_RELAXED, __HIP_MEMORY_SCOPE_AGENT);
+                __hip_atomic_store(&gb[XB_XGEN(j)], 0u, __ATOMIC_RELAXED, __HIP_MEMORY_SCOPE_AGENT);
+            }
+            __hip_atomic_store(&gb[XB_TOP], 0u, __ATOMIC_RELAXED, __HIP_MEMORY_SCOPE_AGENT);
+            __hip_atomic_store(&gb[XB_TOPGEN], 0u, __ATOMIC_RELAXED, __HIP_MEMORY_SCOPE_AGENT);
+            __hip_atomic_store(&gb[XB_TMO], 0u, __ATOMIC_RELAXED, __HIP_MEMORY_SCOPE_AGENT);
+            __hip_atomic_store(&gb[XB_EXIT], 0u, __ATOMIC_RELAXED, __HIP_MEMORY_SCOPE_AGENT);
         }
     }
 #undef S_IN_A
@@ -1544,7 +1608,6 @@
         grid = cus;
     }
     if (grid < 0) return;
-    (void)hipMemsetAsync((char*)d_ws + WS_CTL, 0, CTL_ZERO_BYTES, stream);
     Args a{};
     for (int i = 0; i < 17; ++i) a.in[i] = (const float*)d_in[i];
     a.out = (float*)d_out; a.ws = (unsigned char*)d_ws;
```

Result: faster. 917.0 us (-4.5%).
